# Kernel optimization log

Hardware: AMD Instinct MI355X
Metric: run time of the kernel (lower is better)

Reference implementation:

```python
"""One inference step (DEPTH layers) of a hybrid chunk-causal streaming encoder.

Layer: x -> x + W_out( sigmoid(g_a) * SWA(h) + sigmoid(g_h) * HGRN2(h) ), h = RMSNorm(x)
       x -> x + SwiGLU(RMSNorm(x));  final RMSNorm after the stack.
Branches read one combined input projection of h whose columns are split into
[attn q | attn k | attn v | hgrn q | hgrn forget | hgrn input | hgrn out-gate | gate_attn | gate_hgrn].
  SWA  : grouped-query softmax attention, 16 q heads / 2 kv heads, head_dim 64, learned per-head
         sink logits, T5 relative-position bias (32 buckets, shared table). Chunk-causal window:
         a frame in chunk c reads chunks c-2, c-1, c (window 128 rounded to whole chunks).
  HGRN2: 8 heads, state 128x128 per head, f = lb + (1-lb) sigmoid(W_f h), S_t = diag(f_t) S_{t-1}
         + (1-f_t) i_t^T, o_t = S_t^T q_t, per-head RMSNorm * swish(out-gate); exact per-token
         recurrence evaluated block by block (block = CHUNK frames).

Inputs:
  x_prompt   (BATCH, SEQ, D_MODEL)       first chunks of new streams, positions 0..SEQ-1
  x_sample   (DEC_BATCH, DEC_SEQ, D_MODEL) next frames of running streams, positions PAST_LEN..
  cache_k    (DEPTH, DEC_BATCH, WINDOW, N_KV_HEADS, HEAD_DIM)  keys of positions PAST_LEN-WINDOW..PAST_LEN-1
  cache_v    (DEPTH, DEC_BATCH, WINDOW, N_KV_HEADS, HEAD_DIM)
  state_hgrn (DEPTH, DEC_BATCH, HG_HEADS, HG_DK, HG_DV)        HGRN2 matrix state after PAST_LEN frames
  weights (see setup_inputs).
Output tuple:
  (y_prompt        (BATCH, SEQ, D_MODEL),
   y_sample        (DEC_BATCH, DEC_SEQ, D_MODEL),
   new_k_prompt    (DEPTH, BATCH, WINDOW, N_KV_HEADS, HEAD_DIM),
   new_v_prompt    (DEPTH, BATCH, WINDOW, N_KV_HEADS, HEAD_DIM),
   new_state_prompt(DEPTH, BATCH, HG_HEADS, HG_DK, HG_DV),
   new_k_sample    (DEPTH, DEC_BATCH, WINDOW, N_KV_HEADS, HEAD_DIM),
   new_v_sample    (DEPTH, DEC_BATCH, WINDOW, N_KV_HEADS, HEAD_DIM),
   new_state_sample(DEPTH, DEC_BATCH, HG_HEADS, HG_DK, HG_DV))
"""
import math
import jax, jax.numpy as jnp
from jax import lax
import numpy as np

D_MODEL = 1024
BATCH = 8
SEQ = 2048
DEPTH = 1
DEC_BATCH = 8
DEC_SEQ = 16

CHUNK = 64
N_HEADS = 16
N_KV_HEADS = 2
HEAD_DIM = 64
GROUP = N_HEADS // N_KV_HEADS
ATT_WIDTH = N_HEADS * HEAD_DIM
KV_WIDTH = N_KV_HEADS * HEAD_DIM
WINDOW = 128
WINDOW_CHUNKS = WINDOW // CHUNK
ATTN_SCALE = HEAD_DIM ** -0.5
N_BUCKETS = 32
MAX_DISTANCE = 128
HG_EXPAND = 128
HG_HEADS = D_MODEL // HG_EXPAND
HG_DK = HG_EXPAND
HG_DV = D_MODEL // HG_HEADS
HG_WIDTH = HG_HEADS * HG_DK
HG_VWIDTH = HG_HEADS * HG_DV
D_FF = -(-8 * D_MODEL // (3 * 256)) * 256
IN_WIDTH = ATT_WIDTH + 2 * KV_WIDTH + 2 * HG_WIDTH + 2 * HG_VWIDTH + 2 * D_MODEL
RMS_EPS = 1e-6


def _rmsnorm(x, w):
    xf = x.astype(jnp.float32)
    y = xf * lax.rsqrt(jnp.mean(xf * xf, axis=-1, keepdims=True) + RMS_EPS) * w.astype(jnp.float32)
    return y.astype(x.dtype)


def _split_proj(proj):
    sizes = (ATT_WIDTH, KV_WIDTH, KV_WIDTH, HG_WIDTH, HG_WIDTH, HG_VWIDTH, HG_VWIDTH, D_MODEL, D_MODEL)
    idx = np.cumsum(sizes)[:-1].tolist()
    return jnp.split(proj, idx, axis=-1)


def _t5_bucket(rel):
    nb = N_BUCKETS // 2
    max_exact = nb // 2
    ret = jnp.where(rel > 0, nb, 0)
    n = jnp.abs(rel)
    nf = jnp.maximum(n, 1).astype(jnp.float32)
    large = max_exact + (jnp.log(nf / max_exact) / math.log(MAX_DISTANCE / max_exact)
                         * (nb - max_exact)).astype(jnp.int32)
    large = jnp.minimum(large, nb - 1)
    return ret + jnp.where(n < max_exact, n, large)


def _rel_bias(table, cq, lk):
    rel = jnp.arange(lk, dtype=jnp.int32)[None, :] - WINDOW - jnp.arange(cq, dtype=jnp.int32)[:, None]
    b = table[_t5_bucket(rel)]
    return b.transpose(2, 0, 1).reshape(N_KV_HEADS, GROUP, cq, lk).astype(jnp.float32)


def _attend(q, k, v, sinks, bias, valid):
    s = jnp.einsum('bnqkgd,bnlkd->bnkgql', q, k).astype(jnp.float32) * ATTN_SCALE + bias
    s = jnp.where(valid[None, :, None, None], s, -jnp.inf)
    sink = sinks.astype(jnp.float32).reshape(N_KV_HEADS, GROUP)[None, None, :, :, None]
    m = jnp.maximum(jnp.max(s, axis=-1), sink)
    p = jnp.exp(s - m[..., None])
    denom = jnp.sum(p, axis=-1) + jnp.exp(sink - m)
    p = (p / denom[..., None]).astype(v.dtype)
    return jnp.einsum('bnkgql,bnlkd->bnqkgd', p, v)


def _hgrn_gates(hq, hf, hi, lb):
    b, t, _ = hq.shape
    f = lb + (1.0 - lb) * jax.nn.sigmoid(hf.astype(jnp.float32))

    def heads(a, d):
        return a.reshape(b, t, HG_HEADS, d).transpose(0, 2, 1, 3)

    return (heads(hq.astype(jnp.float32), HG_DK), heads(1.0 - f, HG_DK),
            heads(hi.astype(jnp.float32), HG_DV), heads(jnp.log(f), HG_DK))


def _hgrn_block(s0, q, k, v, logf):
    c = q.shape[2]
    bcum = jnp.cumsum(logf, axis=2)
    inter = jnp.einsum('bhtd,bhde->bhte', q * jnp.exp(bcum), s0)
    causal = (jnp.arange(c)[:, None] >= jnp.arange(c)[None, :])[None, None, :, :, None]
    decay = jnp.exp(jnp.where(causal, bcum[:, :, :, None, :] - bcum[:, :, None, :, :], -jnp.inf))
    a = jnp.einsum('bhtd,bhtsd,bhsd->bhts', q, decay, k)
    intra = jnp.einsum('bhts,bhse->bhte', a, v)
    blast = bcum[:, :, -1:, :]
    s_new = jnp.exp(blast[:, :, 0, :])[..., None] * s0 + jnp.einsum(
        'bhsd,bhse->bhde', k * jnp.exp(blast - bcum), v)
    return s_new, inter + intra


def _hgrn_readout(o, og, gnorm_w):
    b, _, t, _ = o.shape
    o = o.transpose(0, 2, 1, 3)
    o = o * lax.rsqrt(jnp.mean(o * o, axis=-1, keepdims=True) + RMS_EPS) * gnorm_w.astype(jnp.float32)
    o = o * jax.nn.silu(og.astype(jnp.float32).reshape(b, t, HG_HEADS, HG_DV))
    return o.reshape(b, t, HG_VWIDTH).astype(og.dtype)


def _merge(att, hg, ga, gh, w_out):
    return (jax.nn.sigmoid(ga) * att + jax.nn.sigmoid(gh) * hg) @ w_out


def _ffn(x, norm_w, w_gate_up, w_down):
    h = _rmsnorm(x, norm_w)
    g, u = jnp.split(h @ w_gate_up, 2, axis=-1)
    return (jax.nn.silu(g) * u) @ w_down


def _mixer_prompt(x, norm_w, w_in, w_out, sinks, rel_table, lb, gnorm_w):
    b, s, _ = x.shape
    n = s // CHUNK
    h = _rmsnorm(x, norm_w)
    q, k, v, hq, hf, hi, hog, ga, gh = _split_proj(h @ w_in)
    k = k.reshape(b, s, N_KV_HEADS, HEAD_DIM)
    v = v.reshape(b, s, N_KV_HEADS, HEAD_DIM)
    pad = ((0, 0), (WINDOW, 0), (0, 0), (0, 0))
    kp = jnp.pad(k, pad).reshape(b, n + WINDOW_CHUNKS, CHUNK, N_KV_HEADS, HEAD_DIM)
    vp = jnp.pad(v, pad).reshape(b, n + WINDOW_CHUNKS, CHUNK, N_KV_HEADS, HEAD_DIM)
    kw = jnp.concatenate([kp[:, j:j + n] for j in range(WINDOW_CHUNKS + 1)], axis=2)
    vw = jnp.concatenate([vp[:, j:j + n] for j in range(WINDOW_CHUNKS + 1)], axis=2)
    key_chunk = (jnp.arange(n)[:, None, None] - WINDOW_CHUNKS
                 + (jnp.arange(WINDOW + CHUNK) // CHUNK)[None, None, :])
    valid = key_chunk >= 0
    att = _attend(q.reshape(b, n, CHUNK, N_KV_HEADS, GROUP, HEAD_DIM), kw, vw, sinks,
                  _rel_bias(rel_table, CHUNK, WINDOW + CHUNK), valid).reshape(b, s, ATT_WIDTH)
    qh, kh, vh, lf = _hgrn_gates(hq, hf, hi, lb)

    def to_blocks(a):
        return a.reshape(b, HG_HEADS, n, CHUNK, a.shape[-1]).transpose(2, 0, 1, 3, 4)

    s0 = jnp.zeros((b, HG_HEADS, HG_DK, HG_DV), jnp.float32)
    s_fin, o = lax.scan(lambda st, blk: _hgrn_block(st, *blk), s0,
                        (to_blocks(qh), to_blocks(kh), to_blocks(vh), to_blocks(lf)))
    o = o.transpose(1, 2, 0, 3, 4).reshape(b, HG_HEADS, s, HG_DV)
    hg = _hgrn_readout(o, hog, gnorm_w)
    y = x + _merge(att, hg, ga, gh, w_out)
    return y, k[:, s - WINDOW:], v[:, s - WINDOW:], s_fin.astype(x.dtype)


def _mixer_sample(x, cache_k, cache_v, state, norm_w, w_in, w_out, sinks, rel_table, lb, gnorm_w):
    b, t, _ = x.shape
    h = _rmsnorm(x, norm_w)
    q, k, v, hq, hf, hi, hog, ga, gh = _split_proj(h @ w_in)
    k = k.reshape(b, t, N_KV_HEADS, HEAD_DIM)
    v = v.reshape(b, t, N_KV_HEADS, HEAD_DIM)
    k_all = jnp.concatenate([cache_k.astype(k.dtype), k], axis=1)
    v_all = jnp.concatenate([cache_v.astype(v.dtype), v], axis=1)
    valid = jnp.ones((1, 1, WINDOW + t), dtype=bool)
    att = _attend(q.reshape(b, 1, t, N_KV_HEADS, GROUP, HEAD_DIM), k_all[:, None], v_all[:, None],
                  sinks, _rel_bias(rel_table, t, WINDOW + t), valid).reshape(b, t, ATT_WIDTH)
    s_new, o = _hgrn_block(state.astype(jnp.float32), *_hgrn_gates(hq, hf, hi, lb))
    hg = _hgrn_readout(o, hog, gnorm_w)
    y = x + _merge(att, hg, ga, gh, w_out)
    return y, k_all[:, t:], v_all[:, t:], s_new.astype(x.dtype)


def setup_inputs(seed: int = 0) -> dict:
    key = jax.random.key(seed)
    ks = jax.random.split(key, 20)
    f32 = jnp.float32

    def nrm(k, shape, scale):
        return jax.random.normal(k, shape, f32) * scale

    return {
        "x_prompt": nrm(ks[0], (BATCH, SEQ, D_MODEL), 1.0),
        "x_sample": nrm(ks[1], (DEC_BATCH, DEC_SEQ, D_MODEL), 1.0),
        "cache_k": nrm(ks[2], (DEPTH, DEC_BATCH, WINDOW, N_KV_HEADS, HEAD_DIM), 1.0),
        "cache_v": nrm(ks[3], (DEPTH, DEC_BATCH, WINDOW, N_KV_HEADS, HEAD_DIM), 1.0),
        "state_hgrn": nrm(ks[4], (DEPTH, DEC_BATCH, HG_HEADS, HG_DK, HG_DV), 0.3),
        "norm_mix": 1.0 + nrm(ks[5], (DEPTH, D_MODEL), 0.01),
        "w_in": nrm(ks[6], (DEPTH, D_MODEL, IN_WIDTH), D_MODEL ** -0.5),
        "w_out": nrm(ks[7], (DEPTH, D_MODEL, D_MODEL), D_MODEL ** -0.5),
        "attn_sinks": nrm(ks[8], (DEPTH, N_HEADS), 0.5),
        "rel_bias_table": nrm(ks[9], (N_BUCKETS, N_HEADS), 0.1),
        "hgrn_lb": nrm(ks[10], (DEPTH + 1, HG_WIDTH), 0.1),
        "hgrn_norm": 1.0 + nrm(ks[11], (DEPTH, HG_DV), 0.01),
        "norm_ffn": 1.0 + nrm(ks[12], (DEPTH, D_MODEL), 0.01),
        "w_gate_up": nrm(ks[13], (DEPTH, D_MODEL, 2 * D_FF), D_MODEL ** -0.5),
        "w_down": nrm(ks[14], (DEPTH, D_FF, D_MODEL), D_FF ** -0.5),
        "norm_final": 1.0 + nrm(ks[15], (D_MODEL,), 0.01),
    }


def reference(x_prompt, x_sample, cache_k, cache_v, state_hgrn, norm_mix, w_in, w_out, attn_sinks,
              rel_bias_table, hgrn_lb, hgrn_norm, norm_ffn, w_gate_up, w_down, norm_final):
    lb_all = jnp.cumsum(jax.nn.softmax(hgrn_lb.astype(jnp.float32), axis=0), axis=0)
    xp, xs = x_prompt, x_sample
    nkp, nvp, nsp, nks, nvs, nss = [], [], [], [], [], []
    for l in range(DEPTH):
        xp, kp_, vp_, sp_ = _mixer_prompt(xp, norm_mix[l], w_in[l], w_out[l], attn_sinks[l],
                                          rel_bias_table, lb_all[l], hgrn_norm[l])
        xs, ks_, vs_, ss_ = _mixer_sample(xs, cache_k[l], cache_v[l], state_hgrn[l], norm_mix[l], w_in[l],
                                          w_out[l], attn_sinks[l], rel_bias_table, lb_all[l], hgrn_norm[l])
        xp = xp + _ffn(xp, norm_ffn[l], w_gate_up[l], w_down[l])
        xs = xs + _ffn(xs, norm_ffn[l], w_gate_up[l], w_down[l])
        nkp.append(kp_); nvp.append(vp_); nsp.append(sp_)
        nks.append(ks_); nvs.append(vs_); nss.append(ss_)
    y_prompt = _rmsnorm(xp, norm_final)
    y_sample = _rmsnorm(xs, norm_final)
    return (y_prompt, y_sample, jnp.stack(nkp), jnp.stack(nvp), jnp.stack(nsp),
            jnp.stack(nks), jnp.stack(nvs), jnp.stack(nss))
```

## Files before the change

### kernel.hip

```cpp
#include <hip/hip_runtime.h>
#include <cstdio>
#include <cstdint>

#ifndef PROBE_MASK
#define PROBE_MASK 0
#endif
#ifndef MK_N_LAUNCHES
#define MK_N_LAUNCHES 1
#endif

constexpr int O_YP = 0, O_YS = 16777216, O_KP = 16908288, O_VP = 17039360, O_SP = 17170432, O_KS = 18219008, O_VS = 18350080, O_SS = 18481152;
namespace pg8 {
#define PG8_LAS __attribute__((address_space(3)))
typedef unsigned short bf16_t;
typedef short bf16x8 __attribute__((ext_vector_type(8)));
typedef float f32x4 __attribute__((ext_vector_type(4)));
typedef unsigned u32x4 __attribute__((ext_vector_type(4)));
constexpr int BM = 256, BK = 64, HALF = 128, HTB = HALF * BK * 2, STAGE_BYTES = 8 * HTB, NXCD = 8, WGM = 8;

__host__ __device__ __forceinline__ int lds_byte(int r, int c) { const int st = (r >> 4) * 2 + (c >> 5), rr = r & 15, cc = c & 31, ob = rr * 64 + cc * 2; return st * 1024 + (ob ^ (((ob >> 9) & 1) << 5)); }
__host__ __device__ __forceinline__ void stage_rc(int b, int& R, int& C) { const int st = b / 1024, sb = b % 1024, swz = sb ^ (((sb >> 9) & 1) << 5); R = (st >> 1) * 16 + swz / 64; C = (st & 1) * 32 + (swz % 64) / 2; }
__host__ __device__ __forceinline__ int perm32(int rho) { const int n = rho >> 4, i = rho & 15; return 8 * (i >> 2) + 4 * n + (i & 3); }

struct Unit { int pm, pn; };
struct Gemm { const bf16_t* A; const bf16_t* Bt; int M, N, K; };

struct StaticOrder {
    int nM, nN, nwg, G, c;
    __host__ __device__ void init(int M, int N, int G_, int c_) { nM = M / BM; nN = N / BM; nwg = nM * nN; G = G_; c = c_; }
    __host__ __device__ bool next(int i, Unit& u) const {
        const long L = (long)i * G + c; if (L >= nwg) return false;
        int wgid = (int)L; { const int q = nwg / NXCD, r = nwg % NXCD, xcd = wgid % NXCD, off = wgid / NXCD; wgid = (xcd < r ? xcd * (q + 1) : r * (q + 1) + (xcd - r) * q) + off; }
        const int nig = WGM * nN, gid = wgid / nig, fm = gid * WGM, gsz = (nM - fm) < WGM ? (nM - fm) : WGM;
        u.pm = fm + ((wgid % nig) % gsz); u.pn = (wgid % nig) / gsz; return true;
    }
    __device__ __forceinline__ void a_ready(const Unit&) const {}
    __device__ __forceinline__ void done(const Unit&) const {}
};

__device__ __forceinline__ unsigned cvt_pk_bf16(float lo, float hi) { unsigned r; asm volatile("v_cvt_pk_bf16_f32 %0, %1, %2" : "=v"(r) : "v"(lo), "v"(hi)); return r; }


template <int CTRL> __device__ __forceinline__ float dpp0(float v) { return __builtin_bit_cast(float, __builtin_amdgcn_update_dpp(0, __builtin_bit_cast(int, v), CTRL, 0xf, 0xf, true)); }
__device__ __forceinline__ float row_scan16(float v) { v += dpp0<0x111>(v); v += dpp0<0x112>(v); v += dpp0<0x114>(v); v += dpp0<0x118>(v); return v; }
struct EpiProj {
    static constexpr bool PERM = true, AFTER_DRAIN = false;
    bf16_t* Q; bf16_t* KV; bf16_t* H0; size_t hstride; float* out; float qscale;
    bf16_t* QE; bf16_t* QE2; bf16_t* KLP; bf16_t* KLS; float* EBL; const float* lbv;
    __device__ __forceinline__ void gate_tile(const f32x4 (&acc)[2][2][4][2], const Unit& u, int wr, int wc, int fr, int fq) const {
        const int lane = fq * 16 + fr;
        const int colb = (u.pn - 5) * 128 + wc * 32 + 8 * fq;
        const bool samp = (u.pm == 64);
#pragma unroll
        for (int ai = 0; ai < 2; ++ai) {
#pragma unroll
            for (int n = 0; n < 2; ++n) {
                const f32x4 lb = *(const f32x4*)(lbv + colb + 4 * n);
                float gs[4][4], ff[4][4], tot[4][4];
#pragma unroll
                for (int m = 0; m < 4; ++m)
#pragma unroll
                    for (int i = 0; i < 4; ++i) {
                        const float hf = acc[ai][1][m][n][i];
                        const float sg = __builtin_amdgcn_rcpf(1.0f + __builtin_amdgcn_exp2f(-1.4426950408889634f * hf));
                        const float f = lb[i] + (1.0f - lb[i]) * sg;
                        ff[m][i] = f;
                        const float g = __builtin_amdgcn_logf(f) * 0.6931471805599453f;
                        const float sc = row_scan16(g);
                        gs[m][i] = sc;
                        tot[m][i] = __shfl(sc, lane | 15, 64);
                    }
                float bl[4][4];
#pragma unroll
                for (int i = 0; i < 4; ++i) {
                    if (!samp) {
                        float pre = 0.f;
#pragma unroll
                        for (int m = 0; m < 4; ++m) { gs[m][i] += pre; pre += tot[m][i]; }
#pragma unroll
                        for (int m = 0; m < 4; ++m) bl[m][i] = pre;
                    } else {
#pragma unroll
                        for (int m = 0; m < 4; ++m) bl[m][i] = tot[m][i];
                    }
                }
#pragma unroll
                for (int m = 0; m < 4; ++m) {
                    const int row = u.pm * BM + ai * HALF + wr * 64 + m * 16 + fr;
                    float qe[4], q2[4], kl[4];
#pragma unroll
                    for (int i = 0; i < 4; ++i) {
                        const float q = acc[ai][0][m][n][i], b = gs[m][i], d = bl[m][i] - b;
                        qe[i] = q * __builtin_amdgcn_exp2f(1.4426950408889634f * b);
                        q2[i] = q * __builtin_amdgcn_exp2f(-1.4426950408889634f * d);
                        kl[i] = (1.0f - ff[m][i]) * __builtin_amdgcn_exp2f(1.4426950408889634f * d);
                    }
                    const size_t o = (size_t)row * 1024 + colb + 4 * n;
                    uint2 w;
                    w.x = cvt_pk_bf16(qe[0], qe[1]); w.y = cvt_pk_bf16(qe[2], qe[3]); *(uint2*)(QE + o) = w;
                    w.x = cvt_pk_bf16(q2[0], q2[1]); w.y = cvt_pk_bf16(q2[2], q2[3]); *(uint2*)(QE2 + o) = w;
                    w.x = cvt_pk_bf16(kl[0], kl[1]); w.y = cvt_pk_bf16(kl[2], kl[3]);
                    if (row < 16384) *(uint2*)(KLP + o) = w; else *(uint2*)(KLS + (size_t)(row - 16384) * 1024 + colb + 4 * n) = w;
                }
                if (fr == 0) {
                    if (!samp) {
                        const int ci = u.pm * 4 + ai * 2 + wr;
                        f32x4 e;
#pragma unroll
                        for (int i = 0; i < 4; ++i) e[i] = __builtin_amdgcn_exp2f(1.4426950408889634f * bl[0][i]);
                        *(f32x4*)(EBL + (size_t)ci * 1024 + colb + 4 * n) = e;
                    } else if (ai == 0) {
#pragma unroll
                        for (int m = 0; m < 4; ++m) { f32x4 e;
#pragma unroll
                            for (int i = 0; i < 4; ++i) e[i] = __builtin_amdgcn_exp2f(1.4426950408889634f * bl[m][i]);
                            *(f32x4*)(EBL + (size_t)(256 + wr * 4 + m) * 1024 + colb + 4 * n) = e; }
                    }
                }
            }
        }
    }
    __device__ __forceinline__ void operator()(const f32x4 (&acc)[2][2][4][2], const Unit& u, int wr, int wc, int fr, int fq) const {
        if (u.pn >= 5 && u.pn <= 12) { gate_tile(acc, u, wr, wc, fr, fq); return; }
        const int row0 = u.pm * BM + wr * 64 + fr;
        bf16_t* base; int ldc, c0; float sc = 1.f;
        if (u.pn < 4) { base = Q; ldc = 1024; c0 = u.pn * 256; sc = qscale; }
        else if (u.pn == 4) { base = KV; ldc = 256; c0 = 0; }
        else { const int t = (u.pn - 5) >> 2; base = H0 + (size_t)t * hstride; ldc = 1024; c0 = ((u.pn - 5) & 3) * 256; }
        const int col0 = c0 + wc * 32 + 8 * fq;
#pragma unroll
        for (int ai = 0; ai < 2; ++ai)
#pragma unroll
            for (int m = 0; m < 4; ++m) {
                const int row = row0 + ai * HALF + m * 16;
                bf16_t* rowp = base + (size_t)row * ldc + col0;
#pragma unroll
                for (int bj = 0; bj < 2; ++bj) {
                    const f32x4 v0 = acc[ai][bj][m][0] * sc, v1 = acc[ai][bj][m][1] * sc;
                    u32x4 w; w.x = cvt_pk_bf16(v0[0], v0[1]); w.y = cvt_pk_bf16(v0[2], v0[3]); w.z = cvt_pk_bf16(v1[0], v1[1]); w.w = cvt_pk_bf16(v1[2], v1[3]);
                    *(u32x4*)(rowp + bj * HALF) = w;
                }
                if (u.pn == 4) {
                    int orow = -1; int okb = 0, ovb = 0;
                    if (row < 16384) { const int t = row & 2047; if (t >= 1920) { orow = (row >> 11) * 128 + (t - 1920); okb = O_KP; ovb = O_VP; } }
                    else if (row < 16512) { const int rs = row - 16384; orow = (rs >> 4) * 128 + 112 + (rs & 15); okb = O_KS; ovb = O_VS; }
                    if (orow >= 0) {
                        float* kd = out + okb + (size_t)orow * 128 + wc * 32 + 8 * fq;
                        float* vd = out + ovb + (size_t)orow * 128 + wc * 32 + 8 * fq;
                        *(f32x4*)(kd) = acc[ai][0][m][0]; *(f32x4*)(kd + 4) = acc[ai][0][m][1];
                        *(f32x4*)(vd) = acc[ai][1][m][0]; *(f32x4*)(vd + 4) = acc[ai][1][m][1];
                    }
                }
            }
    }
};

struct EpiOut {
    static constexpr bool PERM = true, AFTER_DRAIN = true;
    const float* x; float* Y1; bf16_t* A2; const float* nw; float* rowsq;
    __device__ __forceinline__ void fused(f32x4 (&acc)[2][2][4][2], const Unit& u, int wr, int wc, int fr, int fq, PG8_LAS unsigned char* lds, int wid, int lane) const {
        PG8_LAS float* P = (PG8_LAS float*)lds;
        const int col0 = u.pn * BM + wc * 32 + 8 * fq;
        f32x4 nwv[2][2];
#pragma unroll
        for (int bj = 0; bj < 2; ++bj)
#pragma unroll
            for (int n = 0; n < 2; ++n) nwv[bj][n] = *(const f32x4*)(nw + col0 + bj * HALF + 4 * n);
#pragma unroll
        for (int ai = 0; ai < 2; ++ai)
#pragma unroll
            for (int m = 0; m < 4; ++m) {
                const int rl = ai * HALF + wr * 64 + m * 16 + fr; const size_t off = (size_t)(u.pm * BM + rl) * 1024 + col0;
                float s = 0.f;
#pragma unroll
                for (int bj = 0; bj < 2; ++bj) {
                    const f32x4 xa = *(const f32x4*)(x + off + bj * HALF), xb = *(const f32x4*)(x + off + bj * HALF + 4);
                    const f32x4 y0 = acc[ai][bj][m][0] + xa, y1 = acc[ai][bj][m][1] + xb;
                    *(f32x4*)(Y1 + off + bj * HALF) = y0; *(f32x4*)(Y1 + off + bj * HALF + 4) = y1;
                    s += (y0[0] * y0[0] + y0[1] * y0[1]) + (y0[2] * y0[2] + y0[3] * y0[3]) + (y1[0] * y1[0] + y1[1] * y1[1]) + (y1[2] * y1[2] + y1[3] * y1[3]);
                    const f32x4 a0 = y0 * nwv[bj][0], a1 = y1 * nwv[bj][1];
                    u32x4 w; w.x = cvt_pk_bf16(a0[0], a0[1]); w.y = cvt_pk_bf16(a0[2], a0[3]); w.z = cvt_pk_bf16(a1[0], a1[1]); w.w = cvt_pk_bf16(a1[2], a1[3]);
                    *(u32x4*)(A2 + off + bj * HALF) = w;
                }
                s += __shfl_xor(s, 16); s += __shfl_xor(s, 32);
                if (fq == 0) P[rl * 4 + wc] = s;
                asm volatile("" ::: "memory");
            }
        asm volatile("s_waitcnt lgkmcnt(0)" ::: "memory"); __builtin_amdgcn_s_barrier(); asm volatile("" ::: "memory");
        const int tid = wid * 64 + lane;
        if (tid < 256) { const float t = (P[tid * 4 + 0] + P[tid * 4 + 1]) + (P[tid * 4 + 2] + P[tid * 4 + 3]); rowsq[(size_t)(u.pm * BM + tid) * 4 + u.pn] = t; }
        asm volatile("s_waitcnt lgkmcnt(0)" ::: "memory"); __builtin_amdgcn_s_barrier(); asm volatile("" ::: "memory");
    }
};

struct EpiGU {
    static constexpr bool PERM = true, AFTER_DRAIN = false;
    bf16_t* ACT; const float* rowsq;
    __device__ __forceinline__ void operator()(const f32x4 (&acc)[2][2][4][2], const Unit& u, int wr, int wc, int fr, int fq) const {
        const int row0 = u.pm * BM + wr * 64 + fr, col0 = u.pn * HALF + wc * 32 + 8 * fq;
#pragma unroll
        for (int ai = 0; ai < 2; ++ai)
#pragma unroll
            for (int m = 0; m < 4; ++m) {
                const int row = row0 + ai * HALF + m * 16;
                const f32x4 p = *(const f32x4*)(rowsq + (size_t)row * 4);
                const float rstd = 1.0f / sqrtf(((p[0] + p[1]) + (p[2] + p[3])) * (1.0f / 1024.0f) + 1e-6f);
                float r[8];
#pragma unroll
                for (int n = 0; n < 2; ++n)
#pragma unroll
                    for (int i = 0; i < 4; ++i) {
                        const float g = acc[ai][0][m][n][i] * rstd, uu = acc[ai][1][m][n][i] * rstd;
                        const float sg = __builtin_amdgcn_rcpf(1.0f + __builtin_amdgcn_exp2f(-1.4426950408889634f * g));
                        r[n * 4 + i] = g * sg * uu;
                    }
                u32x4 w; w.x = cvt_pk_bf16(r[0], r[1]); w.y = cvt_pk_bf16(r[2], r[3]); w.z = cvt_pk_bf16(r[4], r[5]); w.w = cvt_pk_bf16(r[6], r[7]);
                *(u32x4*)(ACT + (size_t)row * 2816 + col0) = w;
            }
    }
};

struct EpiDown {
    static constexpr bool PERM = false, AFTER_DRAIN = false;
    float* Y;
    __device__ __forceinline__ void operator()(const f32x4 (&acc)[2][2][4][2], const Unit& u, int wr, int wc, int fr, int fq) const {
        const int row0 = u.pm * BM + wr * 64 + fr, col0 = u.pn * BM + wc * 32 + 4 * fq;
#pragma unroll
        for (int ai = 0; ai < 2; ++ai)
#pragma unroll
            for (int m = 0; m < 4; ++m) { float* rowp = Y + (size_t)(row0 + ai * HALF + m * 16) * 1024 + col0;
#pragma unroll
                for (int bj = 0; bj < 2; ++bj)
#pragma unroll
                    for (int n = 0; n < 2; ++n) { const f32x4 b = *(const f32x4*)(rowp + bj * HALF + n * 16); *(f32x4*)(rowp + bj * HALF + n * 16) = acc[ai][bj][m][n] + b; }
                if (m & 1) asm volatile("" ::: "memory"); }
    }
};

template <class Epi, class Sched, bool ALIGN_EPI = false, bool SP2 = false>
__device__ __forceinline__ void gemm_phase(PG8_LAS unsigned char* lds, const Gemm g, const Sched& S, const Epi& E) {
    const int tid = threadIdx.x, wid = __builtin_amdgcn_readfirstlane(tid >> 6), lane = tid & 63, wr = wid >> 2, wc = wid & 3, fr = lane & 15, fq = lane >> 4;
    const int K = g.K, nt = K / BK;
    unsigned voffA[2], voffB[2];
#pragma unroll
    for (int i = 0; i < 2; ++i) { int R, C; stage_rc(tid * 16 + i * 8192, R, C); const int Rb = Epi::PERM ? ((R & ~31) + perm32(R & 31)) : R;
        voffA[i] = (unsigned)(R * K + C) * 2u; voffB[i] = (unsigned)(Rb * K + C) * 2u; }
    const size_t kstep = (size_t)(BK * 2);
    const size_t hstep = (size_t)HALF * K * 2;
    const size_t tstep = 2 * hstep;
    const unsigned ldsw = (unsigned)wid * 1024u;
    const int aoff = lds_byte(wr * 64 + fr, fq * 8), boff = lds_byte(wc * 32 + fr, fq * 8);
#define PG8_SA(b, h) (((b) * 2 + (h)) * HTB)
#define PG8_SB(b, h) ((4 + (b) * 2 + (h)) * HTB)
#define PG8_STAGE(bufoff, gbase, voff) do { _Pragma("unroll") for (int _i = 0; _i < 2; ++_i) \
        __builtin_amdgcn_global_load_lds((const unsigned*)((const char*)(gbase) + (voff)[_i]), (PG8_LAS unsigned*)(lds + (bufoff) + ldsw + _i * 8192), 16, 0, 0); } while (0)
#define PG8_LDA(dst, b, h) do { _Pragma("unroll") for (int m = 0; m < 4; ++m) _Pragma("unroll") for (int k = 0; k < 2; ++k) dst[m][k] = *(const PG8_LAS bf16x8*)(lds + PG8_SA(b, h) + aoff + m * 2048 + k * 1024); } while (0)
#define PG8_LDB(dst, b, h) do { _Pragma("unroll") for (int n = 0; n < 2; ++n) _Pragma("unroll") for (int k = 0; k < 2; ++k) dst[n][k] = *(const PG8_LAS bf16x8*)(lds + PG8_SB(b, h) + boff + n * 2048 + k * 1024); } while (0)
#define PG8_MMA(ai, bj, At, Bt) do { __builtin_amdgcn_s_setprio(1); _Pragma("unroll") for (int m = 0; m < 4; ++m) _Pragma("unroll") for (int n = 0; n < 2; ++n) _Pragma("unroll") for (int k = 0; k < 2; ++k) \
        acc[ai][bj][m][n] = __builtin_amdgcn_mfma_f32_16x16x32_bf16(Bt[n][k], At[m][k], acc[ai][bj][m][n], 0, 0, 0); __builtin_amdgcn_s_setprio(0); } while (0)
#define PG8_WAIT_V(n) asm volatile("s_waitcnt vmcnt(" #n ")" ::: "memory")
#define PG8_WAIT_L(n) asm volatile("s_waitcnt lgkmcnt(" #n ")" ::: "memory")
#define PG8_BAR __builtin_amdgcn_s_barrier()
#define PG8_SCHED __builtin_amdgcn_sched_barrier(0)
    Unit cur, nxt; int ui = 0;
    if (!S.next(0, cur)) return;
    f32x4 acc[2][2][4][2];
#pragma unroll
    for (int a = 0; a < 2; ++a)
#pragma unroll
        for (int b = 0; b < 2; ++b)
#pragma unroll
            for (int m = 0; m < 4; ++m)
#pragma unroll
                for (int n = 0; n < 2; ++n) acc[a][b][m][n] = (f32x4){0.f, 0.f, 0.f, 0.f};
    bf16x8 At[4][2], B0[2][2], B1[2][2];
    const char* cA = (const char*)g.A + (size_t)cur.pm * tstep; const char* cB = (const char*)g.Bt + (size_t)cur.pn * tstep;
    S.a_ready(cur);
    if constexpr (SP2) {
        PG8_STAGE(PG8_SB(0, 0), cB, voffB); PG8_STAGE(PG8_SB(0, 1), cB + hstep, voffB); PG8_STAGE(PG8_SA(0, 0), cA, voffA); PG8_STAGE(PG8_SA(0, 1), cA + hstep, voffA);
        if (wr == 1) PG8_BAR;
        PG8_WAIT_V(2); PG8_BAR;
        PG8_STAGE(PG8_SB(1, 0), cB + kstep, voffB); PG8_STAGE(PG8_SA(1, 0), cA + kstep, voffA); PG8_STAGE(PG8_SB(1, 1), cB + hstep + kstep, voffB);
        PG8_WAIT_V(6); PG8_BAR;
    } else {
        PG8_STAGE(PG8_SB(0, 0), cB, voffB); PG8_STAGE(PG8_SA(0, 0), cA, voffA); PG8_STAGE(PG8_SB(0, 1), cB + hstep, voffB); PG8_STAGE(PG8_SA(0, 1), cA + hstep, voffA);
        if (wr == 1) PG8_BAR;
        PG8_WAIT_V(4); PG8_BAR;
        PG8_STAGE(PG8_SB(1, 0), cB + kstep, voffB); PG8_STAGE(PG8_SA(1, 0), cA + kstep, voffA); PG8_STAGE(PG8_SB(1, 1), cB + hstep + kstep, voffB);
        PG8_WAIT_V(6); PG8_BAR;
    }
    for (;;) {
        const bool has_next = S.next(ui + 1, nxt);
        const char* nA = has_next ? (const char*)g.A + (size_t)nxt.pm * tstep : cA; const char* nB = has_next ? (const char*)g.Bt + (size_t)nxt.pn * tstep : cB;
        for (int t = 0; t < nt; t += 2) {
            const bool last = (t == nt - 2);
            const char* a1 = cA + (size_t)(t + 1) * kstep;
            const char* a2 = last ? nA : cA + (size_t)(t + 2) * kstep; const char* b2 = last ? nB : cB + (size_t)(t + 2) * kstep;
            const char* a3 = a2 + kstep; const char* b3 = b2 + kstep;
            if (last && has_next) S.a_ready(nxt);
            if constexpr (SP2) {
            PG8_LDB(B0, 0, 0); PG8_LDB(B1, 0, 1); PG8_SCHED; PG8_LDA(At, 0, 0); PG8_STAGE(PG8_SA(1, 1), a1 + hstep, voffA);
            PG8_WAIT_V(8); PG8_WAIT_L(0); PG8_BAR; PG8_MMA(0, 0, At, B0); PG8_MMA(0, 1, At, B1); PG8_BAR; PG8_SCHED;
            PG8_LDA(At, 0, 1); PG8_STAGE(PG8_SB(0, 0), b2, voffB); PG8_STAGE(PG8_SB(0, 1), b2 + hstep, voffB); PG8_STAGE(PG8_SA(0, 0), a2, voffA);
            PG8_WAIT_V(8); PG8_WAIT_L(0); PG8_BAR; PG8_MMA(1, 0, At, B0); PG8_MMA(1, 1, At, B1); PG8_BAR; PG8_SCHED;
            PG8_LDB(B0, 1, 0); PG8_LDB(B1, 1, 1); PG8_SCHED; PG8_LDA(At, 1, 0); PG8_STAGE(PG8_SA(0, 1), a2 + hstep, voffA);
            PG8_WAIT_V(8); PG8_WAIT_L(0); PG8_BAR; PG8_MMA(0, 0, At, B0); PG8_MMA(0, 1, At, B1); PG8_BAR; PG8_SCHED;
            PG8_LDA(At, 1, 1); PG8_STAGE(PG8_SB(1, 0), b3, voffB); PG8_STAGE(PG8_SB(1, 1), b3 + hstep, voffB); PG8_STAGE(PG8_SA(1, 0), a3, voffA);
            PG8_WAIT_V(8); PG8_WAIT_L(0); PG8_BAR; PG8_MMA(1, 0, At, B0); PG8_MMA(1, 1, At, B1); PG8_BAR; PG8_SCHED;
            } else {
            PG8_LDB(B0, 0, 0); PG8_SCHED; PG8_LDA(At, 0, 0); PG8_STAGE(PG8_SA(1, 1), a1 + hstep, voffA);
            PG8_WAIT_L(8); PG8_BAR; PG8_WAIT_L(0); PG8_MMA(0, 0, At, B0); PG8_BAR; PG8_SCHED;
            PG8_LDB(B1, 0, 1); PG8_STAGE(PG8_SB(0, 0), b2, voffB);
            PG8_BAR; PG8_WAIT_L(0); PG8_MMA(0, 1, At, B1); PG8_BAR;
            PG8_LDA(At, 0, 1); PG8_STAGE(PG8_SA(0, 0), a2, voffA);
            PG8_BAR; PG8_WAIT_L(0); PG8_MMA(1, 0, At, B0); PG8_BAR; PG8_SCHED;
            PG8_STAGE(PG8_SB(0, 1), b2 + hstep, voffB);
            PG8_WAIT_V(6); PG8_BAR; PG8_MMA(1, 1, At, B1); PG8_BAR;
            PG8_LDB(B0, 1, 0); PG8_SCHED; PG8_LDA(At, 1, 0); PG8_STAGE(PG8_SA(0, 1), a2 + hstep, voffA);
            PG8_WAIT_L(8); PG8_BAR; PG8_WAIT_L(0); PG8_MMA(0, 0, At, B0); PG8_BAR; PG8_SCHED;
            PG8_LDB(B1, 1, 1); PG8_STAGE(PG8_SB(1, 0), b3, voffB);
            PG8_BAR; PG8_WAIT_L(0); PG8_MMA(0, 1, At, B1); PG8_BAR;
            PG8_LDA(At, 1, 1); PG8_STAGE(PG8_SA(1, 0), a3, voffA);
            PG8_BAR; PG8_WAIT_L(0); PG8_MMA(1, 0, At, B0); PG8_BAR; PG8_SCHED;
            PG8_STAGE(PG8_SB(1, 1), b3 + hstep, voffB);
            PG8_WAIT_V(6); PG8_BAR; PG8_MMA(1, 1, At, B1); PG8_BAR;
            }
        }
        if constexpr (ALIGN_EPI) { if (wr == 0) PG8_BAR; }
        if constexpr (!Epi::AFTER_DRAIN) { E(acc, cur, wr, wc, fr, fq); S.done(cur); }
        if (!has_next) break;
#pragma unroll
        for (int a = 0; a < 2; ++a)
#pragma unroll
            for (int b = 0; b < 2; ++b)
#pragma unroll
                for (int m = 0; m < 4; ++m)
#pragma unroll
                    for (int n = 0; n < 2; ++n) acc[a][b][m][n] = (f32x4){0.f, 0.f, 0.f, 0.f};
        cur = nxt; cA = nA; cB = nB; ++ui;
        if constexpr (ALIGN_EPI) { if (wr == 1) PG8_BAR; }
    }
    PG8_WAIT_V(0);
    if constexpr (!ALIGN_EPI) { if (wr == 0) PG8_BAR; }
    PG8_BAR;
    if constexpr (Epi::AFTER_DRAIN) { E.fused(acc, cur, wr, wc, fr, fq, lds, wid, lane); S.done(cur); }
#undef PG8_SA
#undef PG8_SB
#undef PG8_STAGE
#undef PG8_LDA
#undef PG8_LDB
#undef PG8_MMA
#undef PG8_WAIT_V
#undef PG8_WAIT_L
#undef PG8_BAR
#undef PG8_SCHED
}
}

constexpr int NWAVES = 8;
constexpr int N_LAUNCHES = MK_N_LAUNCHES;
constexpr int PER_PHASE = 8;
constexpr int D = 1024, NBATCH = 8, SEQ = 2048, MP = NBATCH * SEQ, MS = 128, MROWS = 16640;
constexpr int NIN = 7424, DFF = 2816, NGU = 5632;
constexpr float RMS_EPS = 1e-6f;
constexpr float LOG2E = 1.4426950408889634f;
constexpr float C2 = 0.125f * LOG2E;

constexpr size_t MiB = 1u << 20;
constexpr size_t ACTB = (size_t)MROWS * 1024 * 2;
constexpr size_t WS_CTL = 0, CTL_ZERO_BYTES = 1 * MiB;
constexpr size_t WS_WIN = 1 * MiB;
constexpr size_t WS_Q = 16 * MiB;
constexpr size_t WS_KV = WS_Q + ACTB;
constexpr size_t WS_HQ = WS_KV + 8 * MiB + MiB / 2;
constexpr size_t WS_HF = WS_HQ + ACTB, WS_HI = WS_HF + ACTB, WS_HOG = WS_HI + ACTB, WS_GA = WS_HOG + ACTB, WS_GH = WS_GA + ACTB;
constexpr size_t WS_MISC = WS_GH + ACTB;
constexpr size_t WS_A2 = WS_HQ;
constexpr size_t WS_ACT = WS_HF;
constexpr size_t WS_WOUT = WS_GA;
constexpr size_t WS_WGU = WS_WOUT + 2 * MiB, WS_WDN = WS_WGU + 11 * MiB;
static_assert(WS_WDN + (size_t)1024 * 2816 * 2 <= WS_GH, "late weights inside GA");
static_assert(WS_ACT + (size_t)MROWS * DFF * 2 <= WS_GA, "ACT inside HF..HOG");
constexpr size_t WS_BIAS = WS_MISC;
constexpr size_t WS_SINK = WS_BIAS + 16 * 256 * 4;
constexpr size_t WS_LB = WS_SINK + 256;
constexpr size_t WS_ROWSQ = WS_MISC + 64 * 1024;
constexpr size_t WS_Y1S = WS_MISC + 512 * 1024;
constexpr size_t WS_KLS = WS_MISC + 1 * MiB;
constexpr size_t WS_EBL = WS_MISC + 1 * MiB + 512 * 1024;
constexpr size_t WS_END = WS_MISC + 3 * MiB;
static_assert(ACTB + (size_t)16384 * 1024 * 2 <= (size_t)O_KP * 4, "KLP inside d_out's y_prompt + y_sample region");
static_assert(WS_END <= 256 * MiB, "d_ws map");

constexpr int CW_TMO = 0, CW_CODE = 1, CW_BAR = 4096;

constexpr int LDS_BYTES = 147456;
constexpr int LDSCTL_OFF = LDS_BYTES - 512, MISC_OFF = LDSCTL_OFF + 320;

#define GAS __attribute__((address_space(1)))
#define LAS __attribute__((address_space(3)))
typedef unsigned short bf16;
typedef unsigned v4u __attribute__((ext_vector_type(4)));
typedef float f32x4 __attribute__((ext_vector_type(4)));
typedef short bf16x8 __attribute__((ext_vector_type(8)));
typedef GAS unsigned gu32;
#define RLX_AGENT __ATOMIC_RELAXED, __HIP_MEMORY_SCOPE_AGENT
#define LDS_WAIT() asm volatile("s_waitcnt lgkmcnt(0)" ::: "memory")
#define VM_WAIT() asm volatile("s_waitcnt vmcnt(0)" ::: "memory")
__device__ __forceinline__ unsigned f2bf(float f) { unsigned u = __builtin_bit_cast(unsigned, f); return (u + 0x7fffu + ((u >> 16) & 1u)) >> 16; }
__device__ __forceinline__ unsigned pk2(float lo, float hi) { return f2bf(lo) | (f2bf(hi) << 16); }
__device__ __forceinline__ float bf2f(unsigned short h) { return __builtin_bit_cast(float, (unsigned)h << 16); }
__device__ __forceinline__ float bflo(unsigned w) { return __builtin_bit_cast(float, w << 16); }
__device__ __forceinline__ float bfhi(unsigned w) { return __builtin_bit_cast(float, w & 0xffff0000u); }
__device__ __forceinline__ float sigmoidf_(float v) { return 1.0f / (1.0f + __expf(-v)); }
__device__ __forceinline__ float fsig(float v) { return __builtin_amdgcn_rcpf(1.0f + __builtin_amdgcn_exp2f(-1.4426950408889634f * v)); }

#define XB_TMO      128
#define XB_XCNT(j)  (256  + 64 * (j))
#define XB_XSUB(j)  (1280 + 64 * (j))
#define XB_XGEN(j)  (2304 + 64 * (j))
#define XB_TOP      3328
#define XB_TOPGEN   3392
#define XCD_BAR_WORDS 3456
#define XB_SPIN_CAP (1u << 18)
__device__ __forceinline__ unsigned xb_ld(unsigned* p)              { return __hip_atomic_load(p, __ATOMIC_RELAXED, __HIP_MEMORY_SCOPE_AGENT); }
__device__ __forceinline__ unsigned xb_add(unsigned* p, unsigned v) { return __hip_atomic_fetch_add(p, v, __ATOMIC_RELAXED, __HIP_MEMORY_SCOPE_AGENT); }
__device__ __forceinline__ unsigned xb_xcc_id() { return (unsigned)__builtin_amdgcn_s_getreg((3 << 11) | 20) & 0xFu; }
#define XB_SPIN(cond, bar) do { unsigned _sp = 0; while (cond) { __builtin_amdgcn_s_sleep(1); \
    if ((++_sp & 255u) == 0u) { if (xb_ld(&(bar)[XB_TMO])) break; if (_sp > XB_SPIN_CAP) { atomicAdd(&(bar)[XB_TMO], 1u); break; } } } } while (0)
struct XcdBarrier { unsigned* bar; unsigned x; volatile LAS unsigned* st; };
__device__ __forceinline__ XcdBarrier xcd_barrier_post(unsigned* bar, volatile LAS unsigned* st) {
    XcdBarrier b; b.bar = bar; b.x = xb_xcc_id(); b.st = st;
    if (threadIdx.x == 0) (void)xb_add(&bar[XB_XCNT(b.x)], 1u);
    return b;
}
__device__ __forceinline__ void xcd_barrier_complete(unsigned* bar, unsigned x, unsigned& nloc, unsigned& nx) {
    const unsigned G = gridDim.x * gridDim.y * gridDim.z;
    unsigned sum, cnt, mine, sp = 0u;
    for (;;) {
        sum = 0u; cnt = 0u; mine = 0u;
#pragma unroll
        for (unsigned j = 0; j < 16; ++j) { const unsigned c = xb_ld(&bar[XB_XCNT(j)]); sum += c; cnt += (c > 0u) ? 1u : 0u; mine = (j == x) ? c : mine; }
        if (sum == G) break;
        __builtin_amdgcn_s_sleep(1);
        if ((++sp & 255u) == 0u) { if (xb_ld(&bar[XB_TMO])) break; if (sp > XB_SPIN_CAP) { atomicAdd(&bar[XB_TMO], 1u); break; } }
    }
    nloc = mine > 0u ? mine : 1u; nx = cnt > 0u ? cnt : 1u;
}
__device__ __forceinline__ void xcd_barrier(const XcdBarrier& b) {
    asm volatile("s_waitcnt vmcnt(0)" ::: "memory");
    __syncthreads();
    if (threadIdx.x == 0) {
        unsigned* bar = b.bar;
        __builtin_amdgcn_s_waitcnt(0);
        unsigned nloc = b.st[0], nx = b.st[1];
        if (nloc == 0u) { xcd_barrier_complete(bar, b.x, nloc, nx); b.st[0] = nloc; b.st[1] = nx; }
        const unsigned old = xb_add(&bar[XB_XSUB(b.x)], 1u);
        const unsigned gen = old / nloc;
        if (old + 1u == (gen + 1u) * nloc) {
            __builtin_amdgcn_fence(__ATOMIC_RELEASE, "agent");
            asm volatile("s_waitcnt vmcnt(0)" ::: "memory");
            const unsigned og = xb_add(&bar[XB_TOP], 1u);
            const unsigned tg = og / nx;
            if (og + 1u == (tg + 1u) * nx) xb_add(&bar[XB_TOPGEN], 1u);
            else XB_SPIN(xb_ld(&bar[XB_TOPGEN]) == tg, bar);
            __builtin_amdgcn_fence(__ATOMIC_ACQUIRE, "agent");
            xb_add(&bar[XB_XGEN(b.x)], 1u);
            asm volatile("s_waitcnt vmcnt(0)" ::: "memory");
        } else {
            XB_SPIN(xb_ld(&bar[XB_XGEN(b.x)]) == gen, bar);
            __builtin_amdgcn_fence(__ATOMIC_ACQUIRE, "agent");
            asm volatile("s_waitcnt vmcnt(0)" ::: "memory");
        }
    }
    __syncthreads();
}

__device__ __forceinline__ float wave_sum(float v) {
#pragma unroll
    for (int o = 1; o < 64; o <<= 1) v += __shfl_xor(v, o);
    return v;
}
__device__ __forceinline__ void transpose_item(const float* W, int K, int N, bf16* WT, int k0, int src_n0, int dst_n0, LAS float* scr, int lane) {
#pragma unroll 8
    for (int i = 0; i < 32; ++i) { const int kk = 2 * i + (lane >> 5); scr[kk * 33 + (lane & 31)] = W[(size_t)(k0 + kk) * N + src_n0 + (lane & 31)]; }
    LDS_WAIT(); asm volatile("" ::: "memory");
    const int c = lane & 7;
#pragma unroll
    for (int j = 0; j < 4; ++j) { const int n = (lane >> 3) + 8 * j; const LAS float* s = scr + (8 * c) * 33 + n;
        v4u o; o.x = pk2(s[0 * 33], s[1 * 33]); o.y = pk2(s[2 * 33], s[3 * 33]); o.z = pk2(s[4 * 33], s[5 * 33]); o.w = pk2(s[6 * 33], s[7 * 33]);
        *(GAS v4u*)(WT + (size_t)(dst_n0 + n) * K + k0 + 8 * c) = o; }
    LDS_WAIT(); asm volatile("" ::: "memory");
}
__device__ __forceinline__ void rms_row_to_bf16(const float* xrow, const float* nw, bf16* orow, int lane) {
    const GAS f32x4* xr = (const GAS f32x4*)xrow + lane; const GAS f32x4* wr4 = (const GAS f32x4*)nw + lane;
    f32x4 v[4]; float s = 0.f;
#pragma unroll
    for (int j = 0; j < 4; ++j) { v[j] = xr[64 * j]; s += (v[j].x * v[j].x + v[j].y * v[j].y) + (v[j].z * v[j].z + v[j].w * v[j].w); }
    const float rstd = 1.f / sqrtf(wave_sum(s) * (1.f / D) + RMS_EPS);
    GAS unsigned long long* o8 = (GAS unsigned long long*)orow + lane;
#pragma unroll
    for (int j = 0; j < 4; ++j) { const f32x4 w = wr4[64 * j];
        o8[64 * j] = (unsigned long long)pk2(v[j].x * rstd * w.x, v[j].y * rstd * w.y) | ((unsigned long long)pk2(v[j].z * rstd * w.z, v[j].w * rstd * w.w) << 32); }
}
__device__ __forceinline__ void rms_row_f32(const float* xrow, const float* nw, float* orow, int lane) {
    const GAS f32x4* xr = (const GAS f32x4*)xrow + lane; const GAS f32x4* wr4 = (const GAS f32x4*)nw + lane;
    f32x4 v[4]; float s = 0.f;
#pragma unroll
    for (int j = 0; j < 4; ++j) { v[j] = xr[64 * j]; s += (v[j].x * v[j].x + v[j].y * v[j].y) + (v[j].z * v[j].z + v[j].w * v[j].w); }
    const float rstd = 1.f / sqrtf(wave_sum(s) * (1.f / D) + RMS_EPS);
    GAS f32x4* o4 = (GAS f32x4*)orow + lane;
#pragma unroll
    for (int j = 0; j < 4; ++j) { const f32x4 w = wr4[64 * j]; o4[64 * j] = v[j] * rstd * w; }
}
__device__ __forceinline__ int t5_bucket(int rel) {
    const int ret = rel > 0 ? 16 : 0; const int n = rel < 0 ? -rel : rel;
    int b;
    if (n < 8) b = n; else if (n < 12) b = 8; else if (n < 16) b = 9; else if (n < 23) b = 10; else if (n < 32) b = 11; else if (n < 46) b = 12; else if (n < 64) b = 13; else if (n < 91) b = 14; else b = 15;
    return ret + b;
}

struct Args { const float* in[16]; float* out; unsigned char* ws; int ph_lo, ph_hi, li, pad; };

template <int MODE>
__device__ __forceinline__ void skinny_item(int item, const bf16* A, const bf16* Bt, int K, const float* xs, float* Y1S, bf16* A2s, const float* nw, float* rowsq_s, float* outs,
                                            LAS unsigned char* lds, int wave, int lane) {
    const int rg = item >> 2, cb = item & 3; const int fr = lane & 15, fq = lane >> 4;
    const bf16* ap = A + (size_t)(rg * 16 + fr) * K + fq * 8;
    const bf16* bp0 = Bt + (size_t)(cb * 256 + wave * 32 + fr) * K + fq * 8;
    const bf16* bp1 = bp0 + (size_t)16 * K;
    f32x4 acc0 = {0.f, 0.f, 0.f, 0.f}, acc1 = {0.f, 0.f, 0.f, 0.f};
#pragma unroll 4
    for (int k = 0; k < K; k += 32) {
        const bf16x8 a = *(const bf16x8*)(ap + k), b0 = *(const bf16x8*)(bp0 + k), b1 = *(const bf16x8*)(bp1 + k);
        acc0 = __builtin_amdgcn_mfma_f32_16x16x32_bf16(a, b0, acc0, 0, 0, 0);
        acc1 = __builtin_amdgcn_mfma_f32_16x16x32_bf16(a, b1, acc1, 0, 0, 0);
    }
    LAS float* P = (LAS float*)lds;
    float ssq[4];
#pragma unroll
    for (int r = 0; r < 4; ++r) {
        const int row = rg * 16 + fq * 4 + r; const int c0 = cb * 256 + wave * 32 + fr, c1 = c0 + 16;
        if (MODE == 0) {
            const float y0 = xs[(size_t)row * 1024 + c0] + acc0[r], y1 = xs[(size_t)row * 1024 + c1] + acc1[r];
            Y1S[(size_t)row * 1024 + c0] = y0; Y1S[(size_t)row * 1024 + c1] = y1;
            A2s[(size_t)row * 1024 + c0] = (bf16)f2bf(y0 * nw[c0]); A2s[(size_t)row * 1024 + c1] = (bf16)f2bf(y1 * nw[c1]);
            ssq[r] = y0 * y0 + y1 * y1;
        } else {
            outs[(size_t)row * 1024 + c0] = Y1S[(size_t)row * 1024 + c0] + acc0[r];
            outs[(size_t)row * 1024 + c1] = Y1S[(size_t)row * 1024 + c1] + acc1[r];
            ssq[r] = 0.f;
        }
    }
    if (MODE == 0) {
#pragma unroll
        for (int r = 0; r < 4; ++r) { float s = ssq[r]; s += __shfl_xor(s, 1); s += __shfl_xor(s, 2); s += __shfl_xor(s, 4); s += __shfl_xor(s, 8); if (fr == 0) P[(fq * 4 + r) * 8 + wave] = s; }
        LDS_WAIT(); __syncthreads();
        if (wave == 0 && lane < 16) { float t = 0.f;
#pragma unroll
            for (int w = 0; w < 8; ++w) t += P[lane * 8 + w];
            rowsq_s[(size_t)(rg * 16 + lane) * 4 + cb] = t; }
        LDS_WAIT(); __syncthreads();
    }
}

typedef short v4i16_t __attribute__((ext_vector_type(4)));
typedef unsigned v2u __attribute__((ext_vector_type(2)));
__device__ __forceinline__ unsigned offb(unsigned row, unsigned ch) { return 256u * row + 16u * (ch ^ (((row & 3u) << 2) | ((row >> 2) & 3u))); }
__device__ __forceinline__ unsigned cvtpk(float lo, float hi) { unsigned r; asm volatile("v_cvt_pk_bf16_f32 %0, %1, %2" : "=v"(r) : "v"(lo), "v"(hi)); return r; }
struct HgrnItem { int row0, klrow0, nch, nvalid, ebl0; const bf16* KL; const float* S0; float* Sout; };
constexpr int HG_BUF = 65536, HG_A = 131072, HG_RED = 131072 + 8192, HG_EBL = HG_RED + 2048, HG_END = HG_EBL + 1024;
static_assert(HG_END <= LDSCTL_OFF, "HGRN LDS map");
__device__ __forceinline__ void hgrn_stage_load(v4u (&st)[8], f32x4& ste, const float* EBL, const HgrnItem& it, int c, int h, const bf16* QE, const bf16* QE2, const bf16* HI, int tid) {
    if (tid < 32) ste = *(const f32x4*)(EBL + (size_t)(it.ebl0 + c) * 1024 + h * 128 + tid * 4);
#pragma unroll
    for (int k = 0; k < 8; ++k) {
        const int within = tid + 512 * (k & 1), row = within >> 4, ch = within & 15;
        const bf16* src;
        if ((k >> 1) == 0) src = QE + (size_t)(it.row0 + 64 * c + row) * 1024;
        else if ((k >> 1) == 1) src = QE2 + (size_t)(it.row0 + 64 * c + row) * 1024;
        else if ((k >> 1) == 2) src = it.KL + (size_t)(it.klrow0 + 64 * c + row) * 1024;
        else src = HI + (size_t)(it.row0 + 64 * c + row) * 1024;
        if (row < it.nvalid) st[k] = *(const v4u*)(src + h * 128 + ch * 8); else st[k] = (v4u){0u, 0u, 0u, 0u};
    }
}
__device__ __forceinline__ void hgrn_stage_write(const v4u (&st)[8], const f32x4& ste, LAS unsigned char* ebuf, LAS unsigned char* buf, int tid) {
    if (tid < 32) *(LAS f32x4*)(ebuf + tid * 16) = ste;
#pragma unroll
    for (int k = 0; k < 8; ++k) { const int within = tid + 512 * (k & 1), row = within >> 4, ch = within & 15; *(LAS v4u*)(buf + (k >> 1) * 16384 + offb(row, ch)) = st[k]; }
}
__device__ __forceinline__ void hgrn_item(LAS unsigned char* L, const HgrnItem it, int h, const bf16* QE, const bf16* QE2, const bf16* HI, const bf16* HOG, const bf16* GH, bf16* MERGED,
                                          const float* EBL, const float* gnorm, int tid, int wave, int lane, bool do_store) {
    const int r16_ = lane & 15, q4_ = lane >> 4, w = wave;
    f32x4 S[8];
    { const int r16 = r16_, q4 = q4_;
#pragma unroll
    for (int i = 0; i < 8; ++i)
#pragma unroll
        for (int r = 0; r < 4; ++r) S[i][r] = it.S0 ? it.S0[(size_t)(16 * i + 4 * q4 + r) * 128 + 16 * w + r16] : 0.f;
    }
    float gnv[8];
#pragma unroll
    for (int e2 = 0; e2 < 8; ++e2) gnv[e2] = gnorm[(tid & 15) * 8 + e2];
    v4u st[8]; f32x4 ste = {0.f, 0.f, 0.f, 0.f};
    hgrn_stage_load(st, ste, EBL, it, 0, h, QE, QE2, HI, tid);
    hgrn_stage_write(st, ste, L + HG_EBL, L, tid);
    LDS_WAIT(); __syncthreads();
    constexpr int HREP = ((PROBE_MASK >> 3) & 1) ? 2 : 1;
    for (int cc = 0; cc < it.nch * HREP; ++cc) {
        const int c = (HREP == 1) ? cc : (cc % it.nch);
        int r16 = r16_, q4 = q4_; asm volatile("" : "+v"(r16), "+v"(q4));
        const int tq = r16 >> 2, tp = r16 & 3;
        if (HREP == 2) do_store = cc < it.nch;
        LAS unsigned char* B = L + (cc & 1) * HG_BUF;
        LAS unsigned char* QEt = B; LAS unsigned char* Q2t = B + 16384; LAS unsigned char* KLt = B + 32768; LAS unsigned char* Vt = B + 49152;
        if (cc + 1 < it.nch * HREP) hgrn_stage_load(st, ste, EBL, it, (HREP == 1) ? c + 1 : ((cc + 1) % it.nch), h, QE, QE2, HI, tid);
        v4u pf[2][3];
#pragma unroll
        for (int k = 0; k < 2; ++k) { const int within = tid + 512 * k, t = within >> 4, gc = within & 15;
            if (t < it.nvalid) { const size_t gi = (size_t)(it.row0 + 64 * c + t) * 1024 + h * 128 + gc * 8;
                pf[k][0] = *(const v4u*)(HOG + gi); pf[k][1] = *(const v4u*)(GH + gi); pf[k][2] = *(const v4u*)(MERGED + gi); }
            else { pf[k][0] = (v4u){0u, 0u, 0u, 0u}; pf[k][1] = pf[k][0]; pf[k][2] = pf[k][0]; } }
        f32x4 o[4];
#pragma unroll
        for (int tt = 0; tt < 4; ++tt) o[tt] = (f32x4){0.f, 0.f, 0.f, 0.f};
        {
            bf16x8 Sb[4];
#pragma unroll
            for (int s4 = 0; s4 < 4; ++s4) { v4u wv; wv.x = cvtpk(S[2 * s4][0], S[2 * s4][1]); wv.y = cvtpk(S[2 * s4][2], S[2 * s4][3]); wv.z = cvtpk(S[2 * s4 + 1][0], S[2 * s4 + 1][1]); wv.w = cvtpk(S[2 * s4 + 1][2], S[2 * s4 + 1][3]);
                Sb[s4] = __builtin_bit_cast(bf16x8, wv); }
#pragma unroll
            for (int tt = 0; tt < 4; ++tt) { const unsigned t = 16 * tt + r16;
#pragma unroll
                for (int s4 = 0; s4 < 4; ++s4) {
                    const v2u lo = *(const LAS v2u*)(QEt + offb(t, 4 * s4 + (q4 >> 1)) + 8 * (q4 & 1));
                    const v2u hi = *(const LAS v2u*)(QEt + offb(t, 4 * s4 + 2 + (q4 >> 1)) + 8 * (q4 & 1));
                    const v4u av = {lo.x, lo.y, hi.x, hi.y};
                    o[tt] = __builtin_amdgcn_mfma_f32_16x16x32_bf16(__builtin_bit_cast(bf16x8, av), Sb[s4], o[tt], 0, 0, 0);
                } }
        }
#pragma unroll
        for (int k2 = 0; k2 < 2; ++k2) {
            const int idx = 2 * w + k2, sb = idx >> 2, tb = idx & 3;
            f32x4 cacc = {0.f, 0.f, 0.f, 0.f};
            if (tb >= sb) {
#pragma unroll
                for (int ks = 0; ks < 4; ++ks) {
                    const bf16x8 a = *(const LAS bf16x8*)(KLt + offb(16 * sb + r16, 4 * ks + q4));
                    const bf16x8 bq = *(const LAS bf16x8*)(Q2t + offb(16 * tb + r16, 4 * ks + q4));
                    cacc = __builtin_amdgcn_mfma_f32_16x16x32_bf16(a, bq, cacc, 0, 0, 0);
                }
            }
            const int tval = 16 * tb + r16, s0 = 16 * sb + 4 * q4;
            float v[4];
#pragma unroll
            for (int r = 0; r < 4; ++r) v[r] = (tval >= s0 + r) ? cacc[r] : 0.f;
            v2u wv; wv.x = cvtpk(v[0], v[1]); wv.y = cvtpk(v[2], v[3]);
            *(LAS v2u*)(L + HG_A + tval * 128 + (((s0 >> 3) ^ ((tval >> 1) & 7)) << 4) + (s0 & 7) * 2) = wv;
        }
        LDS_WAIT(); __syncthreads();
        bf16x8 Vf[2];
#pragma unroll
        for (int s2 = 0; s2 < 2; ++s2) {
            const v4i16_t lo = __builtin_amdgcn_ds_read_tr16_b64_v4i16((LAS v4i16_t*)(Vt + offb(32 * s2 + 8 * q4 + tq, 2 * w + (tp >> 1)) + 8 * (tp & 1)));
            const v4i16_t hi = __builtin_amdgcn_ds_read_tr16_b64_v4i16((LAS v4i16_t*)(Vt + offb(32 * s2 + 8 * q4 + 4 + tq, 2 * w + (tp >> 1)) + 8 * (tp & 1)));
            Vf[s2] = (bf16x8){lo[0], lo[1], lo[2], lo[3], hi[0], hi[1], hi[2], hi[3]};
        }
#pragma unroll
        for (int tt = 0; tt < 4; ++tt) { const unsigned t = 16 * tt + r16;
#pragma unroll
            for (int s2 = 0; s2 < 2; ++s2) if (s2 == 0 || tt >= 2) {
                const bf16x8 a = *(const LAS bf16x8*)(L + HG_A + t * 128 + (((4 * s2 + q4) ^ ((t >> 1) & 7)) << 4));
                o[tt] = __builtin_amdgcn_mfma_f32_16x16x32_bf16(a, Vf[s2], o[tt], 0, 0, 0);
            } }
        {
#pragma unroll
            for (int i = 0; i < 8; ++i) {
                S[i] = S[i] * *(const LAS f32x4*)(L + HG_EBL + (cc & 1) * 512 + (16 * i + 4 * q4) * 4);
#pragma unroll
                for (int s2 = 0; s2 < 2; ++s2) {
                    const v4i16_t lo = __builtin_amdgcn_ds_read_tr16_b64_v4i16((LAS v4i16_t*)(KLt + offb(32 * s2 + 8 * q4 + tq, 2 * i + (tp >> 1)) + 8 * (tp & 1)));
                    const v4i16_t hi = __builtin_amdgcn_ds_read_tr16_b64_v4i16((LAS v4i16_t*)(KLt + offb(32 * s2 + 8 * q4 + 4 + tq, 2 * i + (tp >> 1)) + 8 * (tp & 1)));
                    const bf16x8 a = (bf16x8){lo[0], lo[1], lo[2], lo[3], hi[0], hi[1], hi[2], hi[3]};
                    S[i] = __builtin_amdgcn_mfma_f32_16x16x32_bf16(a, Vf[s2], S[i], 0, 0, 0);
                }
            }
        }
        LAS float* RED = (LAS float*)(L + HG_RED);
        LAS float* OT = (LAS float*)B;
#pragma unroll
        for (int tt = 0; tt < 4; ++tt)
#pragma unroll
            for (int r = 0; r < 4; ++r) { const int t = 16 * tt + 4 * q4 + r; const float ov = o[tt][r];
                OT[t * 128 + 16 * w + r16] = ov;
                float ss = ov * ov; ss += __shfl_xor(ss, 1); ss += __shfl_xor(ss, 2); ss += __shfl_xor(ss, 4); ss += __shfl_xor(ss, 8);
                if (r16 == 0) RED[t * 8 + w] = ss; }
        LDS_WAIT(); __syncthreads();
#pragma unroll
        for (int k = 0; k < 2; ++k) { const int within = tid + 512 * k, t = within >> 4, gc = within & 15;
            if (t < it.nvalid) {
                const f32x4 r0 = *(const LAS f32x4*)(RED + t * 8), r1 = *(const LAS f32x4*)(RED + t * 8 + 4);
                const float tot = ((r0[0] + r0[1]) + (r0[2] + r0[3])) + ((r1[0] + r1[1]) + (r1[2] + r1[3]));
                const float rstd = 1.0f / sqrtf(tot * (1.0f / 128.0f) + RMS_EPS);
                const f32x4 o0 = *(const LAS f32x4*)(OT + t * 128 + gc * 8), o1 = *(const LAS f32x4*)(OT + t * 128 + gc * 8 + 4);
                const float ov[8] = {o0[0], o0[1], o0[2], o0[3], o1[0], o1[1], o1[2], o1[3]};
                const unsigned hw[4] = {pf[k][0].x, pf[k][0].y, pf[k][0].z, pf[k][0].w}, gw_[4] = {pf[k][1].x, pf[k][1].y, pf[k][1].z, pf[k][1].w}, aw[4] = {pf[k][2].x, pf[k][2].y, pf[k][2].z, pf[k][2].w};
                float res[8];
#pragma unroll
                for (int e2 = 0; e2 < 4; ++e2) {
                    const float og0 = bflo(hw[e2]), og1 = bfhi(hw[e2]), gh0 = bflo(gw_[e2]), gh1 = bfhi(gw_[e2]);
                    res[2 * e2] = bflo(aw[e2]) + fsig(gh0) * (ov[2 * e2] * rstd * gnv[2 * e2] * (og0 * fsig(og0)));
                    res[2 * e2 + 1] = bfhi(aw[e2]) + fsig(gh1) * (ov[2 * e2 + 1] * rstd * gnv[2 * e2 + 1] * (og1 * fsig(og1)));
                }
                v4u wv; wv.x = pk2(res[0], res[1]); wv.y = pk2(res[2], res[3]); wv.z = pk2(res[4], res[5]); wv.w = pk2(res[6], res[7]);
                if (do_store) *(v4u*)(MERGED + (size_t)(it.row0 + 64 * c + t) * 1024 + h * 128 + gc * 8) = wv;
            } }
        if (cc + 1 < it.nch * HREP) hgrn_stage_write(st, ste, L + HG_EBL + ((cc + 1) & 1) * 512, L + ((cc + 1) & 1) * HG_BUF, tid);
        if (HREP == 2 && cc == it.nch - 1) {
#pragma unroll
            for (int i = 0; i < 8; ++i)
#pragma unroll
                for (int r = 0; r < 4; ++r) it.Sout[(size_t)(16 * i + 4 * q4 + r) * 128 + 16 * w + r16] = S[i][r]; }
        LDS_WAIT(); __syncthreads();
    }
#pragma unroll
    for (int i = 0; i < 8; ++i)
#pragma unroll
        for (int r = 0; r < 4; ++r) { if (do_store || S[i][r] == 1234.5678f) it.Sout[(size_t)(16 * i + 4 * q4_ + r) * 128 + 16 * w + r16_] = S[i][r]; }
}

typedef float f32x16 __attribute__((ext_vector_type(16)));
constexpr int AT_K = 0, AT_V = 24576, AT_B = 49152, AT_W = 57344, AT_O = 59392, AT_END = 59392 + 65536, AT_CH = 3072, AT_DH = 12288;
static_assert(AT_END <= LDSCTL_OFF, "attention LDS map");
__device__ __forceinline__ int crow16(int r, int hi) { return (r & 3) + 8 * (r >> 2) + 4 * hi; }
__device__ __forceinline__ void attn_unit(LAS unsigned char* L, int unit, const bf16* QB_, const bf16* KVB, const bf16* GAB, bf16* AG, const float* cache_k, const float* cache_v,
                                          const float* BIAS2, const float* SINK2, int tid, int wave, int lane, bool do_store, float* sinkhole) {
    const bool samp = unit >= 512;
    int b, kvh, qrow0, kt0, nks, nqb;
    if (!samp) { b = unit >> 6; const int c = (unit >> 1) & 31; kvh = unit & 1; qrow0 = b * SEQ + c * 64; kt0 = c >= 2 ? 0 : (2 - c) * 2; nks = 12; nqb = 2; }
    else { const int us = unit - 512; b = us >> 1; kvh = us & 1; qrow0 = MP + b * 16; kt0 = 0; nks = 9; nqb = 1; }
    __syncthreads();
    for (int i = tid; i < nks * 16 * 8; i += 512) {
        const int j = i >> 3, ch = i & 7;
        if (j < kt0 * 32) continue;
        v4u kw, vw;
        if (samp && j < 128) {
            const float* kp = cache_k + ((size_t)(b * 128 + j) * 128 + kvh * 64 + ch * 8); const float* vp = cache_v + ((size_t)(b * 128 + j) * 128 + kvh * 64 + ch * 8);
            const f32x4 k0 = *(const f32x4*)kp, k1 = *(const f32x4*)(kp + 4), v0 = *(const f32x4*)vp, v1 = *(const f32x4*)(vp + 4);
            kw.x = pk2(k0[0], k0[1]); kw.y = pk2(k0[2], k0[3]); kw.z = pk2(k1[0], k1[1]); kw.w = pk2(k1[2], k1[3]);
            vw.x = pk2(v0[0], v0[1]); vw.y = pk2(v0[2], v0[3]); vw.z = pk2(v1[0], v1[1]); vw.w = pk2(v1[2], v1[3]);
        } else {
            const size_t row = samp ? (size_t)(MP + b * 16 + (j - 128)) : (size_t)(qrow0 - 128 + j);
            kw = *(const v4u*)(KVB + row * 256 + kvh * 64 + ch * 8); vw = *(const v4u*)(KVB + row * 256 + 128 + kvh * 64 + ch * 8);
        }
        *(LAS v4u*)(L + AT_K + ch * AT_CH + j * 16) = kw;
        *(LAS v4u*)(L + AT_V + (ch >> 2) * AT_DH + j * 64 + (ch & 3) * 16) = vw;
    }
    for (int i = tid; i < 8 * 256; i += 512) ((LAS float*)(L + AT_B))[i] = BIAS2[(kvh * 8 + (i >> 8)) * 256 + (i & 255)];
    LDS_WAIT(); __syncthreads();
    const int r32 = lane & 31, hi = lane >> 5, g = wave, h16 = kvh * 8 + g;
    const float sk = SINK2[h16];
    LAS float* wsf = (LAS float*)(L + AT_W) + g * 64;
    const LAS float* bs = (const LAS float*)(L + AT_B) + g * 256;
    const LAS unsigned char* kb = L + AT_K + hi * AT_CH + r32 * 16;
    const LAS unsigned char* vb = L + AT_V + ((lane >> 4) & 1) * 32 + (lane & 3) * 8 + (4 * hi + ((lane & 15) >> 2)) * 64;
    for (int qb = 0; qb < nqb; ++qb) {
        const int qloc = qb * 32 + r32;
        const size_t qrow = (size_t)qrow0 + (samp ? (qloc & 15) : qloc);
        bf16x8 qr[4];
#pragma unroll
        for (int d0 = 0; d0 < 4; ++d0) qr[d0] = *(const bf16x8*)(QB_ + qrow * 1024 + h16 * 64 + d0 * 16 + hi * 8);
        v4u gaf[4];
#pragma unroll
        for (int k = 0; k < 4; ++k) { const int ql = k * 8 + (lane >> 3), gc = lane & 7;
            gaf[k] = (!samp || ql < 16) ? *(const v4u*)(GAB + ((size_t)qrow0 + qb * 32 + ql) * 1024 + h16 * 64 + gc * 8) : (v4u){0u, 0u, 0u, 0u}; }
        f32x16 p[6];
#pragma unroll
        for (int kt = 0; kt < 6; ++kt) {
            if (kt >= kt0 && 2 * kt < nks) {
#pragma unroll
                for (int r = 0; r < 16; ++r) p[kt][r] = bs[kt * 32 + crow16(r, hi) - qloc + 63];
#pragma unroll
                for (int d0 = 0; d0 < 4; ++d0) {
                    const bf16x8 kf = *(const LAS bf16x8*)(kb + (2 * d0) * AT_CH + kt * 512);
                    p[kt] = __builtin_amdgcn_mfma_f32_32x32x16_bf16(kf, qr[d0], p[kt], 0, 0, 0);
                }
                if (2 * kt + 1 >= nks) {
#pragma unroll
                    for (int r = 8; r < 16; ++r) p[kt][r] = -1e30f;
                }
            }
        }
        float mx = sk;
#pragma unroll
        for (int kt = 0; kt < 6; ++kt) if (kt >= kt0 && 2 * kt < nks) {
#pragma unroll
            for (int r = 0; r < 16; ++r) mx = fmaxf(mx, p[kt][r]); }
        mx = fmaxf(mx, __shfl_xor(mx, 32));
        float l = 0.f;
#pragma unroll
        for (int kt = 0; kt < 6; ++kt) if (kt >= kt0 && 2 * kt < nks) {
#pragma unroll
            for (int r = 0; r < 16; ++r) { const float e = __builtin_amdgcn_exp2f(p[kt][r] - mx); p[kt][r] = e; l += e; } }
        l += __shfl_xor(l, 32);
        l += __builtin_amdgcn_exp2f(sk - mx);
        f32x16 o[2];
#pragma unroll
        for (int r = 0; r < 16; ++r) { o[0][r] = 0.f; o[1][r] = 0.f; }
#pragma unroll
        for (int kt = 0; kt < 6; ++kt) if (kt >= kt0 && 2 * kt < nks) {
#pragma unroll
            for (int s2 = 0; s2 < 2; ++s2) if (2 * kt + s2 < nks) {
                v4u pw; pw.x = cvtpk(p[kt][8 * s2 + 0], p[kt][8 * s2 + 1]); pw.y = cvtpk(p[kt][8 * s2 + 2], p[kt][8 * s2 + 3]); pw.z = cvtpk(p[kt][8 * s2 + 4], p[kt][8 * s2 + 5]); pw.w = cvtpk(p[kt][8 * s2 + 6], p[kt][8 * s2 + 7]);
                const bf16x8 pa = __builtin_bit_cast(bf16x8, pw);
#pragma unroll
                for (int d0 = 0; d0 < 2; ++d0) {
                    const LAS unsigned char* va = vb + d0 * AT_DH + (2 * kt + s2) * 1024;
                    const v4i16_t lo = __builtin_amdgcn_ds_read_tr16_b64_v4i16((LAS v4i16_t*)va);
                    const v4i16_t hv = __builtin_amdgcn_ds_read_tr16_b64_v4i16((LAS v4i16_t*)(va + 512));
                    const bf16x8 vf = (bf16x8){lo[0], lo[1], lo[2], lo[3], hv[0], hv[1], hv[2], hv[3]};
                    o[d0] = __builtin_amdgcn_mfma_f32_32x32x16_bf16(pa, vf, o[d0], 0, 0, 0);
                }
            } }
        if (hi == 0) wsf[r32] = l;
        LDS_WAIT();
        LAS float* ost = (LAS float*)(L + AT_O) + g * 2048;
#pragma unroll
        for (int r = 0; r < 16; ++r) { const float rl = __builtin_amdgcn_rcpf(wsf[crow16(r, hi)]);
            ost[crow16(r, hi) * 64 + r32] = o[0][r] * rl; ost[crow16(r, hi) * 64 + 32 + r32] = o[1][r] * rl; }
        LDS_WAIT();
#pragma unroll
        for (int k = 0; k < 4; ++k) { const int ql = k * 8 + (lane >> 3), gc = lane & 7;
            if (!samp || ql < 16) {
                const f32x4 o0 = *(const LAS f32x4*)(ost + ql * 64 + gc * 8), o1 = *(const LAS f32x4*)(ost + ql * 64 + gc * 8 + 4);
                const unsigned gws[4] = {gaf[k].x, gaf[k].y, gaf[k].z, gaf[k].w};
                v4u wv;
                wv.x = pk2(o0[0] * fsig(bflo(gws[0])), o0[1] * fsig(bfhi(gws[0]))); wv.y = pk2(o0[2] * fsig(bflo(gws[1])), o0[3] * fsig(bfhi(gws[1])));
                wv.z = pk2(o1[0] * fsig(bflo(gws[2])), o1[1] * fsig(bfhi(gws[2]))); wv.w = pk2(o1[2] * fsig(bflo(gws[3])), o1[3] * fsig(bfhi(gws[3])));
                if (do_store) *(v4u*)(AG + ((size_t)qrow0 + qb * 32 + ql) * 1024 + h16 * 64 + gc * 8) = wv; else if (wv.x == 0x12345678u) *sinkhole = 1.f;
            } }
        LDS_WAIT();
    }
}

__global__ void __launch_bounds__(NWAVES * 64, 2) mk_fwd(Args args) {
    extern __shared__ __attribute__((aligned(16))) unsigned char lds[];
    LAS unsigned char* L = (LAS unsigned char*)lds;
    volatile LAS unsigned* MISC = (volatile LAS unsigned*)(L + MISC_OFF);
    const int tid = threadIdx.x, lane = tid & 63, wave = __builtin_amdgcn_readfirstlane(tid >> 6);
    const int G = gridDim.x; const int bx = blockIdx.x;
    const int vcu = (G % 8 == 0) ? (bx % 8) * (G / 8) + bx / 8 : bx;
    unsigned char* ws = args.ws;
    gu32* ctl = (gu32*)(ws + WS_CTL);
    const float* x_prompt = args.in[0]; const float* x_sample = args.in[1]; const float* cache_k = args.in[2]; const float* cache_v = args.in[3];
    const float* state_in = args.in[4]; const float* norm_mix = args.in[5]; const float* w_in = args.in[6]; const float* w_out = args.in[7];
    const float* sinks = args.in[8]; const float* rel_tab = args.in[9]; const float* hgrn_lb = args.in[10]; const float* hgrn_norm = args.in[11];
    const float* norm_ffn = args.in[12]; const float* w_gu = args.in[13]; const float* w_dn = args.in[14]; const float* norm_final = args.in[15];
    float* out = args.out;
    bf16* WinT = (bf16*)(ws + WS_WIN); bf16* WoutT = (bf16*)(ws + WS_WOUT); bf16* WguT = (bf16*)(ws + WS_WGU); bf16* WdnT = (bf16*)(ws + WS_WDN);
    bf16* QB = (bf16*)(ws + WS_Q); bf16* KVB = (bf16*)(ws + WS_KV); bf16* HQB = (bf16*)(ws + WS_HQ); bf16* HFB = (bf16*)(ws + WS_HF); bf16* HIB = (bf16*)(ws + WS_HI);
    bf16* HOGB = (bf16*)(ws + WS_HOG); bf16* GAB = (bf16*)(ws + WS_GA); bf16* GHB = (bf16*)(ws + WS_GH);
    bf16* A2B = (bf16*)(ws + WS_A2); bf16* ACTB_ = (bf16*)(ws + WS_ACT);
    bf16* XN = (bf16*)out;
    float* BIAS2 = (float*)(ws + WS_BIAS); float* SINK2 = (float*)(ws + WS_SINK); float* LBV = (float*)(ws + WS_LB);
    float* ROWSQ = (float*)(ws + WS_ROWSQ); float* Y1S = (float*)(ws + WS_Y1S);
    bf16* KLP = (bf16*)((unsigned char*)out + ACTB); bf16* KLS = (bf16*)(ws + WS_KLS); float* EBL = (float*)(ws + WS_EBL);

    for (int u = tid; u < (LDS_BYTES - LDSCTL_OFF) / 4; u += NWAVES * 64) ((LAS unsigned*)(L + LDSCTL_OFF))[u] = 0u;
    __syncthreads();
    XcdBarrier bar; bar.bar = (unsigned*)(ctl + CW_BAR); bar.x = 0; bar.st = nullptr;
    if (N_LAUNCHES != PER_PHASE) bar = xcd_barrier_post((unsigned*)(ctl + CW_BAR), MISC + 8);
#define GRID_BAR() do { if (N_LAUNCHES != PER_PHASE) { xcd_barrier(bar); } } while (0)
    const int lo = args.ph_lo, hi = args.ph_hi; const int probe = args.pad;
#define IN(k) (lo <= (k) && (k) < hi)
#define BOTH(k) (IN(k) && IN((k) + 1))
    const int gw = vcu * NWAVES + wave, NGW = G * NWAVES;

    if (IN(0)) {
        LAS float* scr = (LAS float*)(L + wave * 16384);
        constexpr int I_IN = (D / 64) * (NIN / 32);
        for (int it = gw; it < I_IN; it += NGW) { const int nblk = NIN / 32, kb = it / nblk, nb = it % nblk; const int n0 = 32 * nb;
            int src = n0;
            if (n0 >= 1280 && n0 < 3328) { const int r = n0 - 1280; src = (((r >> 7) & 1) ? 2304 : 1280) + (r >> 8) * 128 + (r & 127); }
            transpose_item(w_in, D, NIN, WinT, 64 * kb, src, n0, scr, lane); }
        for (int m = gw; m < MROWS; m += NGW) {
            if (m < MP) rms_row_to_bf16(x_prompt + (size_t)m * D, norm_mix, XN + (size_t)m * D, lane);
            else if (m < MP + MS) rms_row_to_bf16(x_sample + (size_t)(m - MP) * D, norm_mix, XN + (size_t)m * D, lane);
            else { GAS unsigned long long* o8 = (GAS unsigned long long*)(XN + (size_t)m * D) + lane;
#pragma unroll
                for (int j = 0; j < 4; ++j) o8[64 * j] = 0ull; }
        }
        const int gt = vcu * (NWAVES * 64) + tid, NGT = G * NWAVES * 64;
        for (int i = gt; i < 16 * 256; i += NGT) { const int h = i >> 8, idx = i & 255; const int rel = idx - 191; BIAS2[i] = (idx < 255) ? rel_tab[t5_bucket(rel) * 16 + h] * LOG2E : 0.f; }
        for (int i = gt; i < 16; i += NGT) SINK2[i] = sinks[i] * LOG2E;
        for (int i = gt; i < 1024; i += NGT) LBV[i] = 1.0f / (1.0f + __expf(hgrn_lb[1024 + i] - hgrn_lb[i]));
        for (int i = gt; i < 8 * 112 * 32; i += NGT) {
            const int b = i / (112 * 32), r = i % (112 * 32), j = r >> 5, c4 = r & 31;
            const f32x4 kv = *(const f32x4*)(cache_k + ((size_t)(b * 128 + 16 + j) * 128 + c4 * 4));
            const f32x4 vv = *(const f32x4*)(cache_v + ((size_t)(b * 128 + 16 + j) * 128 + c4 * 4));
            *(f32x4*)(out + O_KS + ((size_t)(b * 128 + j) * 128 + c4 * 4)) = kv;
            *(f32x4*)(out + O_VS + ((size_t)(b * 128 + j) * 128 + c4 * 4)) = vv;
        }
        for (int i = gt; i < MROWS * 4; i += NGT) ROWSQ[i] = 0.f;
        if (BOTH(0)) GRID_BAR();
    }

    if (IN(1)) {
        pg8::Gemm g{XN, WinT, MROWS, NIN, D}; pg8::StaticOrder S; S.init(MROWS, NIN, G, bx);
        pg8::EpiProj E{QB, KVB, HQB, ACTB / 2, out, C2, HQB, HFB, KLP, KLS, EBL, LBV};
        pg8::gemm_phase<pg8::EpiProj, pg8::StaticOrder, true, true>(L, g, S, E);
        if constexpr ((PROBE_MASK >> 1) & 1) pg8::gemm_phase<pg8::EpiProj, pg8::StaticOrder, true, true>(L, g, S, E);
        if (BOTH(1)) GRID_BAR();
    }

    if (IN(2)) {
        for (int unit = vcu; unit < 512 + 16; unit += G) attn_unit(L, unit, QB, KVB, GAB, QB, cache_k, cache_v, BIAS2, SINK2, tid, wave, lane, true, Y1S);
        if constexpr ((PROBE_MASK >> 2) & 1) for (int unit = vcu; unit < 512 + 16; unit += G) attn_unit(L, unit, QB, KVB, GAB, QB, cache_k, cache_v, BIAS2, SINK2, tid, wave, lane, probe == 12345, Y1S);
        if (BOTH(2)) GRID_BAR();
    }

    if (IN(3)) {
        {
            LAS float* scr = (LAS float*)(L + wave * 16384);
            constexpr int I_O = (D / 64) * (D / 32), I_GU = (D / 64) * (NGU / 32), I_DN = (DFF / 64) * (D / 32);
            const int cw = ((vcu & 3) == 0) ? -1 : ((vcu >> 2) * 3 + (vcu & 3) - 1) * NWAVES + wave, NCW = (G / 4) * 3 * NWAVES;
            for (int it = cw; it >= 0 && it < I_O + I_GU + I_DN; it += NCW) {
                int r = it;
                if (r < I_O) { const int nblk = D / 32, kb = r / nblk, nb = r % nblk; transpose_item(w_out, D, D, WoutT, 64 * kb, 32 * nb, 32 * nb, scr, lane); continue; } r -= I_O;
                if (r < I_GU) { const int nblk = NGU / 32, kb = r / nblk, nb = r % nblk; const int n0 = 32 * nb;
                    const int src = ((n0 >> 7) & 1) * DFF + (n0 >> 8) * 128 + (n0 & 127);
                    transpose_item(w_gu, D, NGU, WguT, 64 * kb, src, n0, scr, lane); continue; } r -= I_GU;
                { const int nblk = D / 32, kb = r / nblk, nb = r % nblk; transpose_item(w_dn, DFF, D, WdnT, 64 * kb, 32 * nb, 32 * nb, scr, lane); }
            }
            __syncthreads();
        }
        if ((vcu & 3) == 0) {
            const int item = vcu >> 2, sb = item >> 3, h = item & 7;
            HgrnItem ip{sb * SEQ, sb * SEQ, SEQ / 64, 64, sb * 32, KLP, nullptr, out + O_SP + (size_t)(sb * 8 + h) * 128 * 128};
            hgrn_item(L, ip, h, HQB, HFB, HIB, HOGB, GHB, QB, EBL, hgrn_norm, tid, wave, lane, true);
            HgrnItem is{MP + sb * 16, sb * 16, 1, 16, 256 + sb, KLS, state_in + (size_t)(sb * 8 + h) * 128 * 128, out + O_SS + (size_t)(sb * 8 + h) * 128 * 128};
            hgrn_item(L, is, h, HQB, HFB, HIB, HOGB, GHB, QB, EBL, hgrn_norm, tid, wave, lane, true);
        }
        if (BOTH(3)) GRID_BAR();
    }

    if (IN(4)) {
        if (vcu < 32) skinny_item<0>(vcu, QB + (size_t)MP * 1024, WoutT, D, x_sample, Y1S, A2B + (size_t)MP * 1024, norm_ffn, ROWSQ + (size_t)MP * 4, nullptr, L, wave, lane);
        __syncthreads();
        pg8::Gemm g{QB, WoutT, MP, D, D}; pg8::StaticOrder S; S.init(MP, D, G, bx);
        pg8::EpiOut E{x_prompt, out, A2B, norm_ffn, ROWSQ};
        pg8::gemm_phase<pg8::EpiOut, pg8::StaticOrder, false, true>(L, g, S, E);
        if constexpr ((PROBE_MASK >> 4) & 1) pg8::gemm_phase<pg8::EpiOut, pg8::StaticOrder, false, true>(L, g, S, E);
        if (BOTH(4)) GRID_BAR();
    }

    if (IN(5)) {
        pg8::Gemm g{A2B, WguT, MROWS, NGU, D}; pg8::StaticOrder S; S.init(MROWS, NGU, G, bx);
        pg8::EpiGU E{ACTB_, ROWSQ};
        pg8::gemm_phase<pg8::EpiGU, pg8::StaticOrder, true, true>(L, g, S, E);
        if constexpr ((PROBE_MASK >> 5) & 1) pg8::gemm_phase<pg8::EpiGU, pg8::StaticOrder, true, true>(L, g, S, E);
        if (BOTH(5)) GRID_BAR();
    }

    if (IN(6)) {
        if (vcu < 32) skinny_item<1>(vcu, ACTB_ + (size_t)MP * DFF, WdnT, DFF, nullptr, Y1S, nullptr, nullptr, nullptr, out + O_YS, L, wave, lane);
        __syncthreads();
        pg8::Gemm g{ACTB_, WdnT, MP, D, DFF}; pg8::StaticOrder S; S.init(MP, D, G, bx);
        pg8::EpiDown E{out};
        pg8::gemm_phase<pg8::EpiDown, pg8::StaticOrder, false, true>(L, g, S, E);
        if (BOTH(6)) GRID_BAR();
    }

    if (IN(7)) {
        for (int m = gw; m < MP + MS; m += NGW) { float* r = (m < MP) ? out + (size_t)m * D : out + O_YS + (size_t)(m - MP) * D; rms_row_f32(r, norm_final, r, lane); }
    }
#undef IN
#undef BOTH
}

extern "C" void kernel_launch(void* const* d_in, const int* in_sizes, int n_in, void* d_out, int out_size, void* d_ws, size_t ws_size, hipStream_t stream) {
    if (n_in != 16 || ws_size < WS_END) { fprintf(stderr, "kernel_launch: unexpected n_in %d / ws_size %zu\n", n_in, ws_size); return; }
    (void)hipFuncSetAttribute((const void*)mk_fwd, hipFuncAttributeMaxDynamicSharedMemorySize, LDS_BYTES);
    const int grid = 256;
    (void)hipMemsetAsync((char*)d_ws + WS_CTL, 0, CTL_ZERO_BYTES, stream);
    Args a{};
    for (int i = 0; i < 16; ++i) a.in[i] = (const float*)d_in[i];
    a.out = (float*)d_out; a.ws = (unsigned char*)d_ws; a.pad = PROBE_MASK;
    if (N_LAUNCHES == 1) {
        a.ph_lo = 0; a.ph_hi = PER_PHASE; a.li = 0;
        hipLaunchKernelGGL(mk_fwd, dim3(grid), dim3(NWAVES * 64), LDS_BYTES, stream, a);
    } else {
        for (int li = 0; li < PER_PHASE; ++li) { a.ph_lo = li; a.ph_hi = li + 1; a.li = li;
            hipLaunchKernelGGL(mk_fwd, dim3(grid), dim3(NWAVES * 64), LDS_BYTES, stream, a); }
    }
}
```

Baseline: 1.024 ms.

## Split HGRN2 into state-scan overlapped with attention and parallel per-chunk output phase

```diff
diff --git a/kernel.hip b/kernel.hip
--- a/kernel.hip
+++ b/kernel.hip
@@ -87,34 +87,32 @@
 #pragma unroll
                 for (int m = 0; m < 4; ++m) {
                     const int row = u.pm * BM + ai * HALF + wr * 64 + m * 16 + fr;
-                    float qe[4], q2[4], kl[4];
+                    float qe[4], kl[4];
 #pragma unroll
                     for (int i = 0; i < 4; ++i) {
                         const float q = acc[ai][0][m][n][i], b = gs[m][i], d = bl[m][i] - b;
                         qe[i] = q * __builtin_amdgcn_exp2f(1.4426950408889634f * b);
-                        q2[i] = q * __builtin_amdgcn_exp2f(-1.4426950408889634f * d);
                         kl[i] = (1.0f - ff[m][i]) * __builtin_amdgcn_exp2f(1.4426950408889634f * d);
                     }
                     const size_t o = (size_t)row * 1024 + colb + 4 * n;
                     uint2 w;
                     w.x = cvt_pk_bf16(qe[0], qe[1]); w.y = cvt_pk_bf16(qe[2], qe[3]); *(uint2*)(QE + o) = w;
-                    w.x = cvt_pk_bf16(q2[0], q2[1]); w.y = cvt_pk_bf16(q2[2], q2[3]); *(uint2*)(QE2 + o) = w;
                     w.x = cvt_pk_bf16(kl[0], kl[1]); w.y = cvt_pk_bf16(kl[2], kl[3]);
                     if (row < 16384) *(uint2*)(KLP + o) = w; else *(uint2*)(KLS + (size_t)(row - 16384) * 1024 + colb + 4 * n) = w;
                 }
                 if (fr == 0) {
                     if (!samp) {
                         const int ci = u.pm * 4 + ai * 2 + wr;
-                        f32x4 e;
-#pragma unroll
-                        for (int i = 0; i < 4; ++i) e[i] = __builtin_amdgcn_exp2f(1.4426950408889634f * bl[0][i]);
-                        *(f32x4*)(EBL + (size_t)ci * 1024 + colb + 4 * n) = e;
+                        f32x4 e, re;
+#pragma unroll
+                        for (int i = 0; i < 4; ++i) { e[i] = __builtin_amdgcn_exp2f(1.4426950408889634f * bl[0][i]); re[i] = __builtin_amdgcn_exp2f(-1.4426950408889634f * bl[0][i]); }
+                        *(f32x4*)(EBL + (size_t)ci * 1024 + colb + 4 * n) = e; *(f32x4*)(EBL + (size_t)(264 + ci) * 1024 + colb + 4 * n) = re;
                     } else if (ai == 0) {
 #pragma unroll
-                        for (int m = 0; m < 4; ++m) { f32x4 e;
-#pragma unroll
-                            for (int i = 0; i < 4; ++i) e[i] = __builtin_amdgcn_exp2f(1.4426950408889634f * bl[m][i]);
-                            *(f32x4*)(EBL + (size_t)(256 + wr * 4 + m) * 1024 + colb + 4 * n) = e; }
+                        for (int m = 0; m < 4; ++m) { f32x4 e, re;
+#pragma unroll
+                            for (int i = 0; i < 4; ++i) { e[i] = __builtin_amdgcn_exp2f(1.4426950408889634f * bl[m][i]); re[i] = __builtin_amdgcn_exp2f(-1.4426950408889634f * bl[m][i]); }
+                            *(f32x4*)(EBL + (size_t)(256 + wr * 4 + m) * 1024 + colb + 4 * n) = e; *(f32x4*)(EBL + (size_t)(264 + 256 + wr * 4 + m) * 1024 + colb + 4 * n) = re; }
                     }
                 }
             }
@@ -377,9 +375,11 @@
 constexpr size_t WS_MISC = WS_GH + ACTB;
 constexpr size_t WS_A2 = WS_HQ;
 constexpr size_t WS_ACT = WS_HF;
-constexpr size_t WS_WOUT = WS_GA;
-constexpr size_t WS_WGU = WS_WOUT + 2 * MiB, WS_WDN = WS_WGU + 11 * MiB;
-static_assert(WS_WDN + (size_t)1024 * 2816 * 2 <= WS_GH, "late weights inside GA");
+constexpr size_t WS_WOUT = WS_WIN;
+constexpr size_t WS_WGU = WS_WOUT + 2 * MiB, WS_WDN = WS_KV;
+constexpr size_t WS_SBA = WS_HF;
+static_assert(WS_WGU + (size_t)5632 * 1024 * 2 <= WS_Q && WS_WDN + (size_t)1024 * 2816 * 2 <= WS_HQ, "late weights");
+static_assert((size_t)1024 * 32768 <= ACTB, "state slots fit GA / XN");
 static_assert(WS_ACT + (size_t)MROWS * DFF * 2 <= WS_GA, "ACT inside HF..HOG");
 constexpr size_t WS_BIAS = WS_MISC;
 constexpr size_t WS_SINK = WS_BIAS + 16 * 256 * 4;
@@ -388,7 +388,7 @@
 constexpr size_t WS_Y1S = WS_MISC + 512 * 1024;
 constexpr size_t WS_KLS = WS_MISC + 1 * MiB;
 constexpr size_t WS_EBL = WS_MISC + 1 * MiB + 512 * 1024;
-constexpr size_t WS_END = WS_MISC + 3 * MiB;
+constexpr size_t WS_END = WS_MISC + 4 * MiB;
 static_assert(ACTB + (size_t)16384 * 1024 * 2 <= (size_t)O_KP * 4, "KLP inside d_out's y_prompt + y_sample region");
 static_assert(WS_END <= 256 * MiB, "d_ws map");
 
@@ -568,75 +568,147 @@
 typedef unsigned v2u __attribute__((ext_vector_type(2)));
 __device__ __forceinline__ unsigned offb(unsigned row, unsigned ch) { return 256u * row + 16u * (ch ^ (((row & 3u) << 2) | ((row >> 2) & 3u))); }
 __device__ __forceinline__ unsigned cvtpk(float lo, float hi) { unsigned r; asm volatile("v_cvt_pk_bf16_f32 %0, %1, %2" : "=v"(r) : "v"(lo), "v"(hi)); return r; }
-struct HgrnItem { int row0, klrow0, nch, nvalid, ebl0; const bf16* KL; const float* S0; float* Sout; };
-constexpr int HG_BUF = 65536, HG_A = 131072, HG_RED = 131072 + 8192, HG_EBL = HG_RED + 2048, HG_END = HG_EBL + 1024;
-static_assert(HG_END <= LDSCTL_OFF, "HGRN LDS map");
-__device__ __forceinline__ void hgrn_stage_load(v4u (&st)[8], f32x4& ste, const float* EBL, const HgrnItem& it, int c, int h, const bf16* QE, const bf16* QE2, const bf16* HI, int tid) {
+constexpr int SC_BUF = 32768, SC_EBL = 65536, SC_END = SC_EBL + 1024;
+struct ScanItem { int row0, klrow0, nch, nvalid, ebl0; const bf16* KL; const float* S0; float* Sout; unsigned char* sb0; int sbstep; };
+__device__ __forceinline__ void scan_stage_load(v4u (&st)[4], f32x4& ste, const float* EBL, const ScanItem& it, int c, int h, const bf16* HI, int tid) {
     if (tid < 32) ste = *(const f32x4*)(EBL + (size_t)(it.ebl0 + c) * 1024 + h * 128 + tid * 4);
 #pragma unroll
-    for (int k = 0; k < 8; ++k) {
+    for (int k = 0; k < 4; ++k) {
+        const int within = tid + 512 * (k & 1), row = within >> 4, ch = within & 15;
+        const bf16* src = ((k >> 1) == 0) ? it.KL + (size_t)(it.klrow0 + 64 * c + row) * 1024 : HI + (size_t)(it.row0 + 64 * c + row) * 1024;
+        if (row < it.nvalid) st[k] = *(const v4u*)(src + h * 128 + ch * 8); else st[k] = (v4u){0u, 0u, 0u, 0u};
+    }
+}
+__device__ __forceinline__ void scan_stage_write(const v4u (&st)[4], const f32x4& ste, LAS unsigned char* ebuf, LAS unsigned char* buf, int tid) {
+    if (tid < 32) *(LAS f32x4*)(ebuf + tid * 16) = ste;
+#pragma unroll
+    for (int k = 0; k < 4; ++k) { const int within = tid + 512 * (k & 1), row = within >> 4, ch = within & 15; *(LAS v4u*)(buf + (k >> 1) * 16384 + offb(row, ch)) = st[k]; }
+}
+__device__ __forceinline__ void hgrn_scan(LAS unsigned char* L, const ScanItem it, int h, const bf16* HI, const float* EBL, bool store_first, int tid, int wave, int lane) {
+    const int r16_ = lane & 15, q4_ = lane >> 4, w = wave;
+    f32x4 S[8];
+#pragma unroll
+    for (int i = 0; i < 8; ++i)
+#pragma unroll
+        for (int r = 0; r < 4; ++r) S[i][r] = it.S0 ? it.S0[(size_t)(16 * i + 4 * q4_ + r) * 128 + 16 * w + r16_] : 0.f;
+    v4u sa[4], sb_[4]; f32x4 ea = {0.f, 0.f, 0.f, 0.f}, eb = ea;
+    scan_stage_load(sa, ea, EBL, it, 0, h, HI, tid);
+    __syncthreads();
+    scan_stage_write(sa, ea, L + SC_EBL, L, tid);
+    if (it.nch > 1) scan_stage_load(sa, ea, EBL, it, 1, h, HI, tid);
+    LDS_WAIT(); __syncthreads();
+#define SCAN_STEP(c) do { \
+        int r16 = r16_, q4 = q4_; asm volatile("" : "+v"(r16), "+v"(q4)); \
+        const int tq = r16 >> 2, tp = r16 & 3; \
+        LAS unsigned char* B = L + ((c) & 1) * SC_BUF; LAS unsigned char* KLt = B; LAS unsigned char* Vt = B + 16384; \
+        if ((c) > 0 || store_first) { \
+            unsigned char* sp = it.sb0 + (size_t)(c) * it.sbstep + (16 * w + r16) * 256 + 8 * q4; \
+            _Pragma("unroll") for (int i = 0; i < 8; ++i) { v2u wv; wv.x = cvtpk(S[i][0], S[i][1]); wv.y = cvtpk(S[i][2], S[i][3]); *(v2u*)(sp + 32 * i) = wv; } \
+        } \
+        bf16x8 Vf[2]; \
+        _Pragma("unroll") for (int s2 = 0; s2 < 2; ++s2) { \
+            const v4i16_t lo = __builtin_amdgcn_ds_read_tr16_b64_v4i16((LAS v4i16_t*)(Vt + offb(32 * s2 + 8 * q4 + tq, 2 * w + (tp >> 1)) + 8 * (tp & 1))); \
+            const v4i16_t hi = __builtin_amdgcn_ds_read_tr16_b64_v4i16((LAS v4i16_t*)(Vt + offb(32 * s2 + 8 * q4 + 4 + tq, 2 * w + (tp >> 1)) + 8 * (tp & 1))); \
+            Vf[s2] = (bf16x8){lo[0], lo[1], lo[2], lo[3], hi[0], hi[1], hi[2], hi[3]}; } \
+        _Pragma("unroll") for (int i = 0; i < 8; ++i) { \
+            S[i] = S[i] * *(const LAS f32x4*)(L + SC_EBL + ((c) & 1) * 512 + (16 * i + 4 * q4) * 4); \
+            _Pragma("unroll") for (int s2 = 0; s2 < 2; ++s2) { \
+                const v4i16_t lo = __builtin_amdgcn_ds_read_tr16_b64_v4i16((LAS v4i16_t*)(KLt + offb(32 * s2 + 8 * q4 + tq, 2 * i + (tp >> 1)) + 8 * (tp & 1))); \
+                const v4i16_t hi = __builtin_amdgcn_ds_read_tr16_b64_v4i16((LAS v4i16_t*)(KLt + offb(32 * s2 + 8 * q4 + 4 + tq, 2 * i + (tp >> 1)) + 8 * (tp & 1))); \
+                const bf16x8 a = (bf16x8){lo[0], lo[1], lo[2], lo[3], hi[0], hi[1], hi[2], hi[3]}; \
+                S[i] = __builtin_amdgcn_mfma_f32_16x16x32_bf16(a, Vf[s2], S[i], 0, 0, 0); } } \
+    } while (0)
+    for (int c = 0; c < it.nch; c += 2) {
+        if (c + 2 < it.nch) scan_stage_load(sb_, eb, EBL, it, c + 2, h, HI, tid);
+        SCAN_STEP(c);
+        if (c + 1 < it.nch) scan_stage_write(sa, ea, L + SC_EBL + 512, L + SC_BUF, tid);
+        LDS_WAIT(); __syncthreads();
+        if (c + 1 >= it.nch) break;
+        if (c + 3 < it.nch) scan_stage_load(sa, ea, EBL, it, c + 3, h, HI, tid);
+        SCAN_STEP(c + 1);
+        if (c + 2 < it.nch) scan_stage_write(sb_, eb, L + SC_EBL, L, tid);
+        LDS_WAIT(); __syncthreads();
+    }
+#undef SCAN_STEP
+#pragma unroll
+    for (int i = 0; i < 8; ++i)
+#pragma unroll
+        for (int r = 0; r < 4; ++r) it.Sout[(size_t)(16 * i + 4 * q4_ + r) * 128 + 16 * w + r16_] = S[i][r];
+}
+
+constexpr int HG_BUF = 65536, HG_A = 131072, HG_RED = 131072 + 8192, HG_END = HG_RED + 2048;
+static_assert(HG_END <= LDSCTL_OFF && SC_END <= LDSCTL_OFF, "HGRN LDS map");
+struct OutItem { int row0, klrow0, nvalid, h, ebl; const bf16* KL; const unsigned char* sb; };
+struct OutCtx { const bf16* QE; const float* REBL; const bf16* HI; const bf16* HOG; const bf16* GH; bf16* MERGED; const bf16* KLP; const bf16* KLS; const unsigned char* SBA; const unsigned char* SBB; };
+__device__ __forceinline__ OutItem out_item(int p, const OutCtx& X) {
+    OutItem it;
+    if (p < 2048) { const int b = p >> 8, h = (p >> 5) & 7, c = p & 31; it.row0 = b * SEQ + c * 64; it.klrow0 = it.row0; it.nvalid = 64; it.h = h; it.KL = X.KLP;
+        const int slot = (p >> 5) * 32 + c; it.ebl = b * 32 + c; it.sb = (c == 0) ? nullptr : (slot < 1024 ? X.SBA + (size_t)slot * 32768 : X.SBB + (size_t)(slot - 1024) * 32768); }
+    else { const int q = p - 2048, b = q >> 3, h = q & 7; it.row0 = MP + b * 16; it.klrow0 = b * 16; it.nvalid = 16; it.h = h; it.KL = X.KLS; it.ebl = 256 + b;
+        const int slot = q * 32; it.sb = slot < 1024 ? X.SBA + (size_t)slot * 32768 : X.SBB + (size_t)(slot - 1024) * 32768; }
+    return it;
+}
+__device__ __forceinline__ void out_stage_load(v4u (&st)[6], f32x4 (&rb)[2], const OutItem& it, const OutCtx& X, int tid) {
+    rb[0] = *(const f32x4*)(X.REBL + (size_t)it.ebl * 1024 + it.h * 128 + (tid & 15) * 8); rb[1] = *(const f32x4*)(X.REBL + (size_t)it.ebl * 1024 + it.h * 128 + (tid & 15) * 8 + 4);
+#pragma unroll
+    for (int k = 0; k < 6; ++k) {
         const int within = tid + 512 * (k & 1), row = within >> 4, ch = within & 15;
         const bf16* src;
-        if ((k >> 1) == 0) src = QE + (size_t)(it.row0 + 64 * c + row) * 1024;
-        else if ((k >> 1) == 1) src = QE2 + (size_t)(it.row0 + 64 * c + row) * 1024;
-        else if ((k >> 1) == 2) src = it.KL + (size_t)(it.klrow0 + 64 * c + row) * 1024;
-        else src = HI + (size_t)(it.row0 + 64 * c + row) * 1024;
-        if (row < it.nvalid) st[k] = *(const v4u*)(src + h * 128 + ch * 8); else st[k] = (v4u){0u, 0u, 0u, 0u};
-    }
-}
-__device__ __forceinline__ void hgrn_stage_write(const v4u (&st)[8], const f32x4& ste, LAS unsigned char* ebuf, LAS unsigned char* buf, int tid) {
-    if (tid < 32) *(LAS f32x4*)(ebuf + tid * 16) = ste;
-#pragma unroll
-    for (int k = 0; k < 8; ++k) { const int within = tid + 512 * (k & 1), row = within >> 4, ch = within & 15; *(LAS v4u*)(buf + (k >> 1) * 16384 + offb(row, ch)) = st[k]; }
-}
-__device__ __forceinline__ void hgrn_item(LAS unsigned char* L, const HgrnItem it, int h, const bf16* QE, const bf16* QE2, const bf16* HI, const bf16* HOG, const bf16* GH, bf16* MERGED,
-                                          const float* EBL, const float* gnorm, int tid, int wave, int lane, bool do_store) {
+        if ((k >> 1) == 0) src = X.QE + (size_t)(it.row0 + row) * 1024;
+        else if ((k >> 1) == 1) src = it.KL + (size_t)(it.klrow0 + row) * 1024;
+        else src = X.HI + (size_t)(it.row0 + row) * 1024;
+        if (row < it.nvalid) st[k] = *(const v4u*)(src + it.h * 128 + ch * 8); else st[k] = (v4u){0u, 0u, 0u, 0u};
+    }
+}
+__device__ __forceinline__ void out_stage_write(const v4u (&st)[6], const f32x4 (&rb)[2], LAS unsigned char* buf, int tid) {
+#pragma unroll
+    for (int k = 0; k < 6; ++k) { const int within = tid + 512 * (k & 1), row = within >> 4, ch = within & 15;
+        const int tile = (k >> 1) == 0 ? 0 : (k >> 1) + 1;
+        *(LAS v4u*)(buf + tile * 16384 + offb(row, ch)) = st[k];
+        if ((k >> 1) == 0) { v4u q2;
+            q2.x = pk2(bflo(st[k].x) * rb[0][0], bfhi(st[k].x) * rb[0][1]); q2.y = pk2(bflo(st[k].y) * rb[0][2], bfhi(st[k].y) * rb[0][3]);
+            q2.z = pk2(bflo(st[k].z) * rb[1][0], bfhi(st[k].z) * rb[1][1]); q2.w = pk2(bflo(st[k].w) * rb[1][2], bfhi(st[k].w) * rb[1][3]);
+            *(LAS v4u*)(buf + 16384 + offb(row, ch)) = q2; } }
+}
+__device__ __forceinline__ void hgrn_out(LAS unsigned char* L, const OutCtx X, int p0, int pstep, int pend, const float* gnorm, int tid, int wave, int lane) {
     const int r16_ = lane & 15, q4_ = lane >> 4, w = wave;
-    f32x4 S[8];
-    { const int r16 = r16_, q4 = q4_;
-#pragma unroll
-    for (int i = 0; i < 8; ++i)
-#pragma unroll
-        for (int r = 0; r < 4; ++r) S[i][r] = it.S0 ? it.S0[(size_t)(16 * i + 4 * q4 + r) * 128 + 16 * w + r16] : 0.f;
-    }
+    if (p0 >= pend) return;
     float gnv[8];
 #pragma unroll
     for (int e2 = 0; e2 < 8; ++e2) gnv[e2] = gnorm[(tid & 15) * 8 + e2];
-    v4u st[8]; f32x4 ste = {0.f, 0.f, 0.f, 0.f};
-    hgrn_stage_load(st, ste, EBL, it, 0, h, QE, QE2, HI, tid);
-    hgrn_stage_write(st, ste, L + HG_EBL, L, tid);
+    v4u st[6]; f32x4 rb[2];
+    OutItem it = out_item(p0, X);
+    out_stage_load(st, rb, it, X, tid);
+    __syncthreads();
+    out_stage_write(st, rb, L, tid);
     LDS_WAIT(); __syncthreads();
-    constexpr int HREP = ((PROBE_MASK >> 3) & 1) ? 2 : 1;
-    for (int cc = 0; cc < it.nch * HREP; ++cc) {
-        const int c = (HREP == 1) ? cc : (cc % it.nch);
+    int cc = 0;
+    for (int p = p0; p < pend; p += pstep, ++cc) {
         int r16 = r16_, q4 = q4_; asm volatile("" : "+v"(r16), "+v"(q4));
         const int tq = r16 >> 2, tp = r16 & 3;
-        if (HREP == 2) do_store = cc < it.nch;
         LAS unsigned char* B = L + (cc & 1) * HG_BUF;
         LAS unsigned char* QEt = B; LAS unsigned char* Q2t = B + 16384; LAS unsigned char* KLt = B + 32768; LAS unsigned char* Vt = B + 49152;
-        if (cc + 1 < it.nch * HREP) hgrn_stage_load(st, ste, EBL, it, (HREP == 1) ? c + 1 : ((cc + 1) % it.nch), h, QE, QE2, HI, tid);
+        const bool has_next = p + pstep < pend;
+        OutItem nx = it; if (has_next) { nx = out_item(p + pstep, X); out_stage_load(st, rb, nx, X, tid); }
         v4u pf[2][3];
 #pragma unroll
         for (int k = 0; k < 2; ++k) { const int within = tid + 512 * k, t = within >> 4, gc = within & 15;
-            if (t < it.nvalid) { const size_t gi = (size_t)(it.row0 + 64 * c + t) * 1024 + h * 128 + gc * 8;
-                pf[k][0] = *(const v4u*)(HOG + gi); pf[k][1] = *(const v4u*)(GH + gi); pf[k][2] = *(const v4u*)(MERGED + gi); }
+            if (t < it.nvalid) { const size_t gi = (size_t)(it.row0 + t) * 1024 + it.h * 128 + gc * 8;
+                pf[k][0] = *(const v4u*)(X.HOG + gi); pf[k][1] = *(const v4u*)(X.GH + gi); pf[k][2] = *(const v4u*)(X.MERGED + gi); }
             else { pf[k][0] = (v4u){0u, 0u, 0u, 0u}; pf[k][1] = pf[k][0]; pf[k][2] = pf[k][0]; } }
         f32x4 o[4];
 #pragma unroll
         for (int tt = 0; tt < 4; ++tt) o[tt] = (f32x4){0.f, 0.f, 0.f, 0.f};
-        {
+        if (it.sb) {
             bf16x8 Sb[4];
 #pragma unroll
-            for (int s4 = 0; s4 < 4; ++s4) { v4u wv; wv.x = cvtpk(S[2 * s4][0], S[2 * s4][1]); wv.y = cvtpk(S[2 * s4][2], S[2 * s4][3]); wv.z = cvtpk(S[2 * s4 + 1][0], S[2 * s4 + 1][1]); wv.w = cvtpk(S[2 * s4 + 1][2], S[2 * s4 + 1][3]);
-                Sb[s4] = __builtin_bit_cast(bf16x8, wv); }
+            for (int s4 = 0; s4 < 4; ++s4) Sb[s4] = *(const bf16x8*)(it.sb + (16 * w + r16) * 256 + (32 * s4 + 8 * q4) * 2);
 #pragma unroll
             for (int tt = 0; tt < 4; ++tt) { const unsigned t = 16 * tt + r16;
 #pragma unroll
                 for (int s4 = 0; s4 < 4; ++s4) {
-                    const v2u lo = *(const LAS v2u*)(QEt + offb(t, 4 * s4 + (q4 >> 1)) + 8 * (q4 & 1));
-                    const v2u hi = *(const LAS v2u*)(QEt + offb(t, 4 * s4 + 2 + (q4 >> 1)) + 8 * (q4 & 1));
-                    const v4u av = {lo.x, lo.y, hi.x, hi.y};
-                    o[tt] = __builtin_amdgcn_mfma_f32_16x16x32_bf16(__builtin_bit_cast(bf16x8, av), Sb[s4], o[tt], 0, 0, 0);
+                    const bf16x8 a = *(const LAS bf16x8*)(QEt + offb(t, 4 * s4 + q4));
+                    o[tt] = __builtin_amdgcn_mfma_f32_16x16x32_bf16(a, Sb[s4], o[tt], 0, 0, 0);
                 } }
         }
 #pragma unroll
@@ -673,19 +745,6 @@
                 const bf16x8 a = *(const LAS bf16x8*)(L + HG_A + t * 128 + (((4 * s2 + q4) ^ ((t >> 1) & 7)) << 4));
                 o[tt] = __builtin_amdgcn_mfma_f32_16x16x32_bf16(a, Vf[s2], o[tt], 0, 0, 0);
             } }
-        {
-#pragma unroll
-            for (int i = 0; i < 8; ++i) {
-                S[i] = S[i] * *(const LAS f32x4*)(L + HG_EBL + (cc & 1) * 512 + (16 * i + 4 * q4) * 4);
-#pragma unroll
-                for (int s2 = 0; s2 < 2; ++s2) {
-                    const v4i16_t lo = __builtin_amdgcn_ds_read_tr16_b64_v4i16((LAS v4i16_t*)(KLt + offb(32 * s2 + 8 * q4 + tq, 2 * i + (tp >> 1)) + 8 * (tp & 1)));
-                    const v4i16_t hi = __builtin_amdgcn_ds_read_tr16_b64_v4i16((LAS v4i16_t*)(KLt + offb(32 * s2 + 8 * q4 + 4 + tq, 2 * i + (tp >> 1)) + 8 * (tp & 1)));
-                    const bf16x8 a = (bf16x8){lo[0], lo[1], lo[2], lo[3], hi[0], hi[1], hi[2], hi[3]};
-                    S[i] = __builtin_amdgcn_mfma_f32_16x16x32_bf16(a, Vf[s2], S[i], 0, 0, 0);
-                }
-            }
-        }
         LAS float* RED = (LAS float*)(L + HG_RED);
         LAS float* OT = (LAS float*)B;
 #pragma unroll
@@ -713,20 +772,12 @@
                     res[2 * e2 + 1] = bfhi(aw[e2]) + fsig(gh1) * (ov[2 * e2 + 1] * rstd * gnv[2 * e2 + 1] * (og1 * fsig(og1)));
                 }
                 v4u wv; wv.x = pk2(res[0], res[1]); wv.y = pk2(res[2], res[3]); wv.z = pk2(res[4], res[5]); wv.w = pk2(res[6], res[7]);
-                if (do_store) *(v4u*)(MERGED + (size_t)(it.row0 + 64 * c + t) * 1024 + h * 128 + gc * 8) = wv;
+                *(v4u*)(X.MERGED + (size_t)(it.row0 + t) * 1024 + it.h * 128 + gc * 8) = wv;
             } }
-        if (cc + 1 < it.nch * HREP) hgrn_stage_write(st, ste, L + HG_EBL + ((cc + 1) & 1) * 512, L + ((cc + 1) & 1) * HG_BUF, tid);
-        if (HREP == 2 && cc == it.nch - 1) {
-#pragma unroll
-            for (int i = 0; i < 8; ++i)
-#pragma unroll
-                for (int r = 0; r < 4; ++r) it.Sout[(size_t)(16 * i + 4 * q4 + r) * 128 + 16 * w + r16] = S[i][r]; }
+        if (has_next) out_stage_write(st, rb, L + ((cc + 1) & 1) * HG_BUF, tid);
         LDS_WAIT(); __syncthreads();
-    }
-#pragma unroll
-    for (int i = 0; i < 8; ++i)
-#pragma unroll
-        for (int r = 0; r < 4; ++r) { if (do_store || S[i][r] == 1234.5678f) it.Sout[(size_t)(16 * i + 4 * q4_ + r) * 128 + 16 * w + r16_] = S[i][r]; }
+        it = nx;
+    }
 }
 
 typedef float f32x16 __attribute__((ext_vector_type(16)));
@@ -907,40 +958,48 @@
 
     if (IN(1)) {
         pg8::Gemm g{XN, WinT, MROWS, NIN, D}; pg8::StaticOrder S; S.init(MROWS, NIN, G, bx);
-        pg8::EpiProj E{QB, KVB, HQB, ACTB / 2, out, C2, HQB, HFB, KLP, KLS, EBL, LBV};
+        pg8::EpiProj E{QB, KVB, HQB, ACTB / 2, out, C2, HQB, nullptr, KLP, KLS, EBL, LBV};
         pg8::gemm_phase<pg8::EpiProj, pg8::StaticOrder, true, true>(L, g, S, E);
         if constexpr ((PROBE_MASK >> 1) & 1) pg8::gemm_phase<pg8::EpiProj, pg8::StaticOrder, true, true>(L, g, S, E);
         if (BOTH(1)) GRID_BAR();
     }
 
     if (IN(2)) {
-        for (int unit = vcu; unit < 512 + 16; unit += G) attn_unit(L, unit, QB, KVB, GAB, QB, cache_k, cache_v, BIAS2, SINK2, tid, wave, lane, true, Y1S);
-        if constexpr ((PROBE_MASK >> 2) & 1) for (int unit = vcu; unit < 512 + 16; unit += G) attn_unit(L, unit, QB, KVB, GAB, QB, cache_k, cache_v, BIAS2, SINK2, tid, wave, lane, probe == 12345, Y1S);
+        if ((vcu & 3) == 0) {
+            const int item = vcu >> 2, sb = item >> 3, h = item & 7;
+            unsigned char* sbp = (item < 32) ? ws + WS_SBA + (size_t)item * 32 * 32768 : (unsigned char*)out + (size_t)(item - 32) * 32 * 32768;
+            ScanItem ip{sb * SEQ, sb * SEQ, SEQ / 64, 64, sb * 32, KLP, nullptr, out + O_SP + (size_t)item * 128 * 128, sbp, 32768};
+            hgrn_scan(L, ip, h, HIB, EBL, false, tid, wave, lane);
+            if constexpr ((PROBE_MASK >> 3) & 1) hgrn_scan(L, ip, h, HIB, EBL, false, tid, wave, lane);
+            ScanItem is{MP + sb * 16, sb * 16, 1, 16, 256 + sb, KLS, state_in + (size_t)item * 128 * 128, out + O_SS + (size_t)item * 128 * 128, sbp, 0};
+            hgrn_scan(L, is, h, HIB, EBL, true, tid, wave, lane);
+        } else {
+            const int aw = (vcu >> 2) * 3 + (vcu & 3) - 1, NAW = (G / 4) * 3;
+            {
+                LAS float* scr = (LAS float*)(L + wave * 16384);
+                constexpr int I_O = (D / 64) * (D / 32), I_GU = (D / 64) * (NGU / 32);
+                for (int it = aw * NWAVES + wave; it < I_O + I_GU; it += NAW * NWAVES) {
+                    int r = it;
+                    if (r < I_O) { const int nblk = D / 32, kb = r / nblk, nb = r % nblk; transpose_item(w_out, D, D, WoutT, 64 * kb, 32 * nb, 32 * nb, scr, lane); continue; } r -= I_O;
+                    { const int nblk = NGU / 32, kb = r / nblk, nb = r % nblk; const int n0 = 32 * nb;
+                      const int src = ((n0 >> 7) & 1) * DFF + (n0 >> 8) * 128 + (n0 & 127);
+                      transpose_item(w_gu, D, NGU, WguT, 64 * kb, src, n0, scr, lane); }
+                }
+            }
+            for (int unit = 527 - aw; unit >= 0; unit -= NAW) attn_unit(L, unit, QB, KVB, GAB, QB, cache_k, cache_v, BIAS2, SINK2, tid, wave, lane, true, Y1S);
+            if constexpr ((PROBE_MASK >> 2) & 1) for (int unit = 527 - aw; unit >= 0; unit -= NAW) attn_unit(L, unit, QB, KVB, GAB, QB, cache_k, cache_v, BIAS2, SINK2, tid, wave, lane, probe == 12345, Y1S);
+        }
         if (BOTH(2)) GRID_BAR();
     }
 
     if (IN(3)) {
         {
             LAS float* scr = (LAS float*)(L + wave * 16384);
-            constexpr int I_O = (D / 64) * (D / 32), I_GU = (D / 64) * (NGU / 32), I_DN = (DFF / 64) * (D / 32);
-            const int cw = ((vcu & 3) == 0) ? -1 : ((vcu >> 2) * 3 + (vcu & 3) - 1) * NWAVES + wave, NCW = (G / 4) * 3 * NWAVES;
-            for (int it = cw; it >= 0 && it < I_O + I_GU + I_DN; it += NCW) {
-                int r = it;
-                if (r < I_O) { const int nblk = D / 32, kb = r / nblk, nb = r % nblk; transpose_item(w_out, D, D, WoutT, 64 * kb, 32 * nb, 32 * nb, scr, lane); continue; } r -= I_O;
-                if (r < I_GU) { const int nblk = NGU / 32, kb = r / nblk, nb = r % nblk; const int n0 = 32 * nb;
-                    const int src = ((n0 >> 7) & 1) * DFF + (n0 >> 8) * 128 + (n0 & 127);
-                    transpose_item(w_gu, D, NGU, WguT, 64 * kb, src, n0, scr, lane); continue; } r -= I_GU;
-                { const int nblk = D / 32, kb = r / nblk, nb = r % nblk; transpose_item(w_dn, DFF, D, WdnT, 64 * kb, 32 * nb, 32 * nb, scr, lane); }
-            }
-            __syncthreads();
-        }
-        if ((vcu & 3) == 0) {
-            const int item = vcu >> 2, sb = item >> 3, h = item & 7;
-            HgrnItem ip{sb * SEQ, sb * SEQ, SEQ / 64, 64, sb * 32, KLP, nullptr, out + O_SP + (size_t)(sb * 8 + h) * 128 * 128};
-            hgrn_item(L, ip, h, HQB, HFB, HIB, HOGB, GHB, QB, EBL, hgrn_norm, tid, wave, lane, true);
-            HgrnItem is{MP + sb * 16, sb * 16, 1, 16, 256 + sb, KLS, state_in + (size_t)(sb * 8 + h) * 128 * 128, out + O_SS + (size_t)(sb * 8 + h) * 128 * 128};
-            hgrn_item(L, is, h, HQB, HFB, HIB, HOGB, GHB, QB, EBL, hgrn_norm, tid, wave, lane, true);
-        }
+            constexpr int I_DN = (DFF / 64) * (D / 32);
+            for (int r = gw; r < I_DN; r += NGW) { const int nblk = D / 32, kb = r / nblk, nb = r % nblk; transpose_item(w_dn, DFF, D, WdnT, 64 * kb, 32 * nb, 32 * nb, scr, lane); }
+        }
+        OutCtx X{HQB, EBL + (size_t)264 * 1024, HIB, HOGB, GHB, QB, KLP, KLS, ws + WS_SBA, (const unsigned char*)out};
+        hgrn_out(L, X, vcu, G, 2048 + 64, hgrn_norm, tid, wave, lane);
         if (BOTH(3)) GRID_BAR();
     }
 
```

Measured after the change: 911.6 us. -11.0%, faster.
